# Optimization experiments

Measured on AMD Instinct MI355X. Metric: run time of the kernel, lower is better.

Reference implementation:

```python
"""One inference step of a 2-layer hybrid decoder trunk with Hymba-style parallel head groups.

Each layer: sandwich RMSNorm around (i) a token-mixing sub-layer whose single combined input
projection feeds four parallel mixers (multi-scale causal pooling | Conformer convolution module |
chunked causal spatial-gating MLP | short gated convolution), concatenated into one output
projection, and (ii) a dense squared-ReLU MLP. Prompt and sample requests share all weights.

Inputs:
  x_prompt    (BATCH, SEQ, D_MODEL)          positions 0..SEQ-1 (new sequences)
  x_sample    (DEC_BATCH, DEC_SEQ, D_MODEL)  positions PAST_LEN..PAST_LEN+DEC_SEQ-1
  state_pool  (DEPTH, DEC_BATCH, POOL_BUF, GROUP_WIDTH)       last 15 pooling-mixer input rows
  state_conv  (DEPTH, DEC_BATCH, CONV_WIDTH-1, GROUP_WIDTH)   last 30 GLU outputs (depthwise conv input)
  state_short (DEPTH, DEC_BATCH, SHORT_WIDTH-1, GROUP_WIDTH)  last 2 gated rows C*h (short conv input)
  weights with a leading DEPTH axis.
Returns the tuple
  (y_prompt (BATCH, SEQ, D_MODEL),
   y_sample (DEC_BATCH, DEC_SEQ, D_MODEL),
   new_pool_prompt  (DEPTH, BATCH, 15, 256),      new_pool_sample  (DEPTH, DEC_BATCH, 15, 256),
   new_conv_prompt  (DEPTH, BATCH, 30, 256),      new_conv_sample  (DEPTH, DEC_BATCH, 30, 256),
   new_short_prompt (DEPTH, BATCH, 2, 256),       new_short_sample (DEPTH, DEC_BATCH, 2, 256),
   chunk_v_sample   (DEPTH, DEC_BATCH, DEC_SEQ, 256))  normalised v rows opening the new 128-chunk
"""
import jax, jax.numpy as jnp
from jax import lax

D_MODEL = 1024
BATCH = 8
SEQ = 2048
DEPTH = 2
DEC_BATCH = 128
DEC_SEQ = 4
PAST_LEN = 16384

MIX_WIDTH = D_MODEL
N_MIXERS = 4
GROUP_WIDTH = MIX_WIDTH // N_MIXERS
N_SUB = 4
SUB_DIM = GROUP_WIDTH // N_SUB
POOL_WINDOWS = (2, 4, 8, 16)
POOL_BUF = max(POOL_WINDOWS) - 1
CONV_WIDTH = 31
SHORT_WIDTH = 3
CHUNK = 128
D_FF = 4 * D_MODEL
EPS = 1e-6
IN_WIDTH = GROUP_WIDTH * (1 + 2 + 2 + 3)


def rms_norm(x, g):
    xf = x.astype(jnp.float32)
    y = xf * lax.rsqrt(jnp.mean(xf * xf, axis=-1, keepdims=True) + EPS)
    return (y * g.astype(jnp.float32)).astype(x.dtype)


def layer_norm(x, g, b):
    xf = x.astype(jnp.float32)
    mu = jnp.mean(xf, axis=-1, keepdims=True)
    xc = xf - mu
    var = jnp.mean(xc * xc, axis=-1, keepdims=True)
    y = xc * lax.rsqrt(var + EPS) * g.astype(jnp.float32) + b.astype(jnp.float32)
    return y.astype(x.dtype)


def causal_depthwise_conv(x, buf, w):
    """x (B,T,C), buf (B,K-1,C) previous inputs, w (K,C); y[t] = sum_k w[k] * in[t-K+1+k]."""
    ext = jnp.concatenate([buf.astype(x.dtype), x], axis=1)
    k = w.shape[0]
    y = lax.conv_general_dilated(ext, w.astype(ext.dtype)[:, None, :], window_strides=(1,),
                                 padding="VALID", dimension_numbers=("NWC", "WIO", "NWC"),
                                 feature_group_count=x.shape[-1])
    return y, ext[:, ext.shape[1] - (k - 1):]


def pool_mixer(a, buf, pos0, w_pool, scale):
    """Multi-scale trailing mean pooling minus identity, per-group linear map, per-channel scale.
    a (B,T,256), buf (B,15,256), w_pool (4,64,64), scale (256,)."""
    bn, t, _ = a.shape
    p = POOL_BUF
    ext = jnp.concatenate([buf.astype(jnp.float32), a.astype(jnp.float32)], axis=1)
    cs = jnp.concatenate([jnp.zeros((bn, 1, GROUP_WIDTH), jnp.float32),
                          jnp.cumsum(ext, axis=1)], axis=1)
    pos = pos0 + jnp.arange(t)
    cur = ext[:, p:]
    outs = []
    for gi, w in enumerate(POOL_WINDOWS):
        sl = slice(gi * SUB_DIM, (gi + 1) * SUB_DIM)
        win_sum = cs[:, p + 1:p + 1 + t, sl] - cs[:, p + 1 - w:p + 1 - w + t, sl]
        cnt = jnp.minimum(w, pos + 1).astype(jnp.float32)[None, :, None]
        outs.append(win_sum / cnt - cur[..., sl])
    d = jnp.stack(outs, axis=2)
    y = jnp.einsum("btgc,gcd->btgd", d, w_pool.astype(jnp.float32)).reshape(bn, t, GROUP_WIDTH)
    y = y * scale.astype(jnp.float32)
    return y.astype(a.dtype), ext[:, ext.shape[1] - p:].astype(a.dtype)


def conformer_conv(z, buf, conv_w, conv_b, ln_g, ln_b):
    """GLU -> causal depthwise conv (31) -> per-head LayerNorm -> swish. z (B,T,512)."""
    p, gate = jnp.split(z, 2, axis=-1)
    g = p * jax.nn.sigmoid(gate)
    c, new_buf = causal_depthwise_conv(g, buf, conv_w)
    c = c + conv_b
    bn, t, _ = c.shape
    c = layer_norm(c.reshape(bn, t, N_SUB, SUB_DIM), ln_g.reshape(N_SUB, SUB_DIM),
                   ln_b.reshape(N_SUB, SUB_DIM))
    return jax.nn.silu(c).reshape(bn, t, GROUP_WIDTH), new_buf


def chunk_spatial_gating(z, ln_g, ln_b, w_s, b_s):
    """u * (W_s v + b) within 128-aligned chunks, W_s lower-triangular per head. z (B,T,512).
    The first local row is a chunk start (positions 0 and PAST_LEN are multiples of CHUNK)."""
    bn, t, _ = z.shape
    u, v = jnp.split(z, 2, axis=-1)
    v = layer_norm(v.reshape(bn, t, N_SUB, SUB_DIM), ln_g.reshape(N_SUB, SUB_DIM),
                   ln_b.reshape(N_SUB, SUB_DIM))
    n_chunks = -(-t // CHUNK)
    pad = n_chunks * CHUNK - t
    vp = jnp.pad(v, ((0, 0), (0, pad), (0, 0), (0, 0))).reshape(bn, n_chunks, CHUNK, N_SUB, SUB_DIM)
    mask = jnp.tril(jnp.ones((CHUNK, CHUNK), dtype=bool))
    w_causal = jnp.where(mask[None], w_s, jnp.zeros((), w_s.dtype))
    s = jnp.einsum("hts,bnshd->bnthd", w_causal, vp) + jnp.transpose(b_s)[None, None, :, :, None]
    s = s.reshape(bn, n_chunks * CHUNK, N_SUB, SUB_DIM)[:, :t].reshape(bn, t, GROUP_WIDTH)
    return u * s, v.reshape(bn, t, GROUP_WIDTH)


def short_gated_conv(z, buf, w):
    """B * conv3(C * h), z (B,T,768) = [B | C | h]."""
    bg, cg, h = jnp.split(z, 3, axis=-1)
    c, new_buf = causal_depthwise_conv(cg * h, buf, w)
    return bg * c, new_buf


def decoder_layer(x, pos0, pool_buf, conv_buf, short_buf, g_mix_pre, g_mix_post, g_ffn_pre,
                  g_ffn_post, w_in, w_out, w_pool, pool_scale, conv_w, conv_b, conv_ln_g,
                  conv_ln_b, sgu_ln_g, sgu_ln_b, sgu_w, sgu_b, short_w, w_up, w_down):
    gw = GROUP_WIDTH
    h = rms_norm(x, g_mix_pre)
    z = h @ w_in
    y_a, nb_pool = pool_mixer(z[..., :gw], pool_buf, pos0, w_pool, pool_scale)
    y_b, nb_conv = conformer_conv(z[..., gw:3 * gw], conv_buf, conv_w, conv_b, conv_ln_g, conv_ln_b)
    y_c, v_rows = chunk_spatial_gating(z[..., 3 * gw:5 * gw], sgu_ln_g, sgu_ln_b, sgu_w, sgu_b)
    y_d, nb_short = short_gated_conv(z[..., 5 * gw:], short_buf, short_w)
    o = jnp.concatenate([y_a, y_b, y_c, y_d], axis=-1) @ w_out
    x = x + rms_norm(o, g_mix_post)
    f = rms_norm(x, g_ffn_pre)
    f = jnp.square(jax.nn.relu(f @ w_up)) @ w_down
    x = x + rms_norm(f, g_ffn_post)
    return x, nb_pool, nb_conv, nb_short, v_rows


def setup_inputs(seed: int = 0) -> dict:
    key = jax.random.key(seed)
    ks = jax.random.split(key, 24)

    def nrm(k, shape, scale):
        return jax.random.normal(k, shape, jnp.float32) * scale

    return {
        "x_prompt": nrm(ks[0], (BATCH, SEQ, D_MODEL), 1.0),
        "x_sample": nrm(ks[1], (DEC_BATCH, DEC_SEQ, D_MODEL), 1.0),
        "state_pool": nrm(ks[2], (DEPTH, DEC_BATCH, POOL_BUF, GROUP_WIDTH), 1.0),
        "state_conv": nrm(ks[3], (DEPTH, DEC_BATCH, CONV_WIDTH - 1, GROUP_WIDTH), 0.5),
        "state_short": nrm(ks[4], (DEPTH, DEC_BATCH, SHORT_WIDTH - 1, GROUP_WIDTH), 1.0),
        "norm_mix_pre": 1.0 + nrm(ks[5], (DEPTH, D_MODEL), 0.1),
        "norm_mix_post": 1.0 + nrm(ks[6], (DEPTH, D_MODEL), 0.1),
        "norm_ffn_pre": 1.0 + nrm(ks[7], (DEPTH, D_MODEL), 0.1),
        "norm_ffn_post": 1.0 + nrm(ks[8], (DEPTH, D_MODEL), 0.1),
        "w_in": nrm(ks[9], (DEPTH, D_MODEL, IN_WIDTH), D_MODEL ** -0.5),
        "w_out": nrm(ks[10], (DEPTH, MIX_WIDTH, D_MODEL), MIX_WIDTH ** -0.5),
        "w_pool": nrm(ks[11], (DEPTH, N_SUB, SUB_DIM, SUB_DIM), SUB_DIM ** -0.5),
        "pool_scale": 1.0 + nrm(ks[12], (DEPTH, GROUP_WIDTH), 0.1),
        "conv_w": nrm(ks[13], (DEPTH, CONV_WIDTH, GROUP_WIDTH), CONV_WIDTH ** -0.5),
        "conv_b": nrm(ks[14], (DEPTH, GROUP_WIDTH), 0.01),
        "conv_ln_g": 1.0 + nrm(ks[15], (DEPTH, GROUP_WIDTH), 0.1),
        "conv_ln_b": nrm(ks[16], (DEPTH, GROUP_WIDTH), 0.01),
        "sgu_ln_g": 1.0 + nrm(ks[17], (DEPTH, GROUP_WIDTH), 0.1),
        "sgu_ln_b": nrm(ks[18], (DEPTH, GROUP_WIDTH), 0.01),
        "sgu_w": nrm(ks[19], (DEPTH, N_SUB, CHUNK, CHUNK), CHUNK ** -0.5),
        "sgu_b": 1.0 + nrm(ks[20], (DEPTH, N_SUB, CHUNK), 0.1),
        "short_w": nrm(ks[21], (DEPTH, SHORT_WIDTH, GROUP_WIDTH), SHORT_WIDTH ** -0.5),
        "w_ffn_up": nrm(ks[22], (DEPTH, D_MODEL, D_FF), D_MODEL ** -0.5),
        "w_ffn_down": nrm(ks[23], (DEPTH, D_FF, D_MODEL), D_FF ** -0.5),
    }


def reference(x_prompt, x_sample, state_pool, state_conv, state_short, norm_mix_pre,
              norm_mix_post, norm_ffn_pre, norm_ffn_post, w_in, w_out, w_pool, pool_scale,
              conv_w, conv_b, conv_ln_g, conv_ln_b, sgu_ln_g, sgu_ln_b, sgu_w, sgu_b, short_w,
              w_ffn_up, w_ffn_down):
    bp = x_prompt.shape[0]
    yp = x_prompt
    ys = x_sample
    pool_p, pool_s, conv_p, conv_s, short_p, short_s, v_s = [], [], [], [], [], [], []
    for l in range(DEPTH):
        params = (norm_mix_pre[l], norm_mix_post[l], norm_ffn_pre[l], norm_ffn_post[l], w_in[l],
                  w_out[l], w_pool[l], pool_scale[l], conv_w[l], conv_b[l], conv_ln_g[l],
                  conv_ln_b[l], sgu_ln_g[l], sgu_ln_b[l], sgu_w[l], sgu_b[l], short_w[l],
                  w_ffn_up[l], w_ffn_down[l])
        yp, pa, pb, pd, _ = decoder_layer(
            yp, 0,
            jnp.zeros((bp, POOL_BUF, GROUP_WIDTH), yp.dtype),
            jnp.zeros((bp, CONV_WIDTH - 1, GROUP_WIDTH), yp.dtype),
            jnp.zeros((bp, SHORT_WIDTH - 1, GROUP_WIDTH), yp.dtype),
            *params)
        ys, sa, sb, sd, sv = decoder_layer(ys, PAST_LEN, state_pool[l], state_conv[l],
                                           state_short[l], *params)
        pool_p.append(pa); pool_s.append(sa)
        conv_p.append(pb); conv_s.append(sb)
        short_p.append(pd); short_s.append(sd)
        v_s.append(sv)
    return (yp, ys, jnp.stack(pool_p), jnp.stack(pool_s), jnp.stack(conv_p), jnp.stack(conv_s),
            jnp.stack(short_p), jnp.stack(short_s), jnp.stack(v_s))
```

## Files before the change

### kernel.hip

```cpp
#include <hip/hip_runtime.h>
#include <hip/hip_cooperative_groups.h>
#include <cstdio>
#include <cstdint>
namespace pg8 {
#define PG8_LAS __attribute__((address_space(3)))
typedef unsigned short bf16_t;
typedef short bf16x8 __attribute__((ext_vector_type(8)));
typedef float f32x4 __attribute__((ext_vector_type(4)));
typedef unsigned u32x4 __attribute__((ext_vector_type(4)));
constexpr int BM = 256, BK = 64, HALF = 128, HTB = HALF * BK * 2  , STAGE_BYTES = 8 * HTB, NXCD = 8, WGM = 8;

__host__ __device__ __forceinline__ int lds_byte(int r, int c) { const int st = (r >> 4) * 2 + (c >> 5), rr = r & 15, cc = c & 31, ob = rr * 64 + cc * 2; return st * 1024 + (ob ^ (((ob >> 9) & 1) << 5)); }
__host__ __device__ __forceinline__ void stage_rc(int b, int& R, int& C) { const int st = b / 1024, sb = b % 1024, swz = sb ^ (((sb >> 9) & 1) << 5); R = (st >> 1) * 16 + swz / 64; C = (st & 1) * 32 + (swz % 64) / 2; }
__host__ __device__ __forceinline__ int perm32(int rho) { const int n = rho >> 4, i = rho & 15; return 8 * (i >> 2) + 4 * n + (i & 3); }

struct Unit { int pm, pn; };
struct Gemm { const bf16_t* A; const bf16_t* Bt; int M, N, K; };

struct StaticOrder {
    int nM, nN, nwg, G, c;
    __host__ __device__ void init(int M, int N, int G_, int c_) { nM = M / BM; nN = N / BM; nwg = nM * nN; G = G_; c = c_; }
    __host__ __device__ bool next(int i, Unit& u) const {
        const long L = (long)i * G + c; if (L >= nwg) return false;
        int wgid = (int)L; { const int q = nwg / NXCD, r = nwg % NXCD, xcd = wgid % NXCD, off = wgid / NXCD; wgid = (xcd < r ? xcd * (q + 1) : r * (q + 1) + (xcd - r) * q) + off; }
        const int nig = WGM * nN, gid = wgid / nig, fm = gid * WGM, gsz = (nM - fm) < WGM ? (nM - fm) : WGM;
        u.pm = fm + ((wgid % nig) % gsz); u.pn = (wgid % nig) / gsz; return true;
    }
    __device__ __forceinline__ void a_ready(const Unit&) const {}
    __device__ __forceinline__ void done(const Unit&) const {}
};

__device__ __forceinline__ unsigned cvt_pk_bf16(float lo, float hi) { unsigned r; asm volatile("v_cvt_pk_bf16_f32 %0, %1, %2" : "=v"(r) : "v"(lo), "v"(hi)); return r; }
__device__ __forceinline__ float relu_sq(float x) { float r; asm volatile("v_max_f32 %0, 0, %1" : "=v"(r) : "v"(x)); return r * r; }
__device__ __forceinline__ void st16_wt(void* p, u32x4 v) { asm volatile("global_store_dwordx4 %0, %1, off sc1" :: "v"(p), "v"(v) : "memory"); }
template <int ACT  > struct EpiBf16 {
    static constexpr bool PERM = true, AFTER_DRAIN = false;
    bf16_t* O; int ldc;
    __device__ __forceinline__ void operator()(const f32x4 (&acc)[2][2][4][2], const Unit& u, int wr, int wc, int fr, int fq) const {
        const int row0 = u.pm * BM + wr * 64 + fr; const int col0 = u.pn * BM + wc * 32 + 8 * fq;
#pragma unroll
        for (int ai = 0; ai < 2; ++ai)
#pragma unroll
            for (int m = 0; m < 4; ++m) { bf16_t* rowp = O + (size_t)(row0 + ai * HALF + m * 16) * ldc + col0;
#pragma unroll
                for (int bj = 0; bj < 2; ++bj) { f32x4 v0 = acc[ai][bj][m][0], v1 = acc[ai][bj][m][1];
                    if (ACT == 1) {
#pragma unroll
                        for (int e = 0; e < 4; ++e) { v0[e] = relu_sq(v0[e]); v1[e] = relu_sq(v1[e]); } }
                    u32x4 w; w.x = cvt_pk_bf16(v0[0], v0[1]); w.y = cvt_pk_bf16(v0[2], v0[3]); w.z = cvt_pk_bf16(v1[0], v1[1]); w.w = cvt_pk_bf16(v1[2], v1[3]);
                    *(u32x4*)(rowp + bj * HALF) = w; } }
    }
};

template <class Epi, class Sched, bool ALIGN_EPI = false, bool SP2 = false>
__device__ __forceinline__ void gemm_phase(PG8_LAS unsigned char* lds, const Gemm g, const Sched& S, const Epi& E, const int tid) {
    const int wid = __builtin_amdgcn_readfirstlane(tid >> 6), lane = tid & 63, wr = wid >> 2, wc = wid & 3, fr = lane & 15, fq = lane >> 4;
    const int K = g.K, nt = K / BK;
    unsigned voffA[2], voffB[2];
#pragma unroll
    for (int i = 0; i < 2; ++i) { int R, C; stage_rc(tid * 16 + i * 8192, R, C); const int Rb = Epi::PERM ? ((R & ~31) + perm32(R & 31)) : R;
        voffA[i] = (unsigned)(R * K + C) * 2u; voffB[i] = (unsigned)(Rb * K + C) * 2u; }
    const size_t kstep = (size_t)(BK * 2);
    const size_t hstep = (size_t)HALF * K * 2;
    const size_t tstep = 2 * hstep;
    const unsigned ldsw = (unsigned)wid * 1024u;
    const int aoff = lds_byte(wr * 64 + fr, fq * 8), boff = lds_byte(wc * 32 + fr, fq * 8);
#define PG8_SA(b, h) (((b) * 2 + (h)) * HTB)
#define PG8_SB(b, h) ((4 + (b) * 2 + (h)) * HTB)
#define PG8_STAGE(bufoff, gbase, voff) do { _Pragma("unroll") for (int _i = 0; _i < 2; ++_i) \
        __builtin_amdgcn_global_load_lds((const unsigned*)((const char*)(gbase) + (voff)[_i]), (PG8_LAS unsigned*)(lds + (bufoff) + ldsw + _i * 8192), 16, 0, 0); } while (0)
#define PG8_LDA(dst, b, h) do { _Pragma("unroll") for (int m = 0; m < 4; ++m) _Pragma("unroll") for (int k = 0; k < 2; ++k) dst[m][k] = *(const PG8_LAS bf16x8*)(lds + PG8_SA(b, h) + aoff + m * 2048 + k * 1024); } while (0)
#define PG8_LDB(dst, b, h) do { _Pragma("unroll") for (int n = 0; n < 2; ++n) _Pragma("unroll") for (int k = 0; k < 2; ++k) dst[n][k] = *(const PG8_LAS bf16x8*)(lds + PG8_SB(b, h) + boff + n * 2048 + k * 1024); } while (0)
#define PG8_MMA(ai, bj, At, Bt) do { __builtin_amdgcn_s_setprio(1); _Pragma("unroll") for (int m = 0; m < 4; ++m) _Pragma("unroll") for (int n = 0; n < 2; ++n) _Pragma("unroll") for (int k = 0; k < 2; ++k) \
        acc[ai][bj][m][n] = __builtin_amdgcn_mfma_f32_16x16x32_bf16(Bt[n][k], At[m][k], acc[ai][bj][m][n], 0, 0, 0); __builtin_amdgcn_s_setprio(0); } while (0)
#define PG8_WAIT_V(n) asm volatile("s_waitcnt vmcnt(" #n ")" ::: "memory")
#define PG8_WAIT_L(n) asm volatile("s_waitcnt lgkmcnt(" #n ")" ::: "memory")
#define PG8_BAR __builtin_amdgcn_s_barrier()
#define PG8_SCHED __builtin_amdgcn_sched_barrier(0)
    Unit cur, nxt; int ui = 0;
    if (!S.next(0, cur)) return;
    f32x4 acc[2][2][4][2];
#pragma unroll
    for (int a = 0; a < 2; ++a)
#pragma unroll
        for (int b = 0; b < 2; ++b)
#pragma unroll
            for (int m = 0; m < 4; ++m)
#pragma unroll
                for (int n = 0; n < 2; ++n) acc[a][b][m][n] = (f32x4){0.f, 0.f, 0.f, 0.f};
    bf16x8 At[4][2], B0[2][2], B1[2][2];
    const char* cA = (const char*)g.A + (size_t)cur.pm * tstep; const char* cB = (const char*)g.Bt + (size_t)cur.pn * tstep;
    S.a_ready(cur);
    if constexpr (SP2) {
        PG8_STAGE(PG8_SB(0, 0), cB, voffB); PG8_STAGE(PG8_SB(0, 1), cB + hstep, voffB); PG8_STAGE(PG8_SA(0, 0), cA, voffA); PG8_STAGE(PG8_SA(0, 1), cA + hstep, voffA);
        if (wr == 1) PG8_BAR;
        PG8_WAIT_V(2); PG8_BAR;
        PG8_STAGE(PG8_SB(1, 0), cB + kstep, voffB); PG8_STAGE(PG8_SA(1, 0), cA + kstep, voffA); PG8_STAGE(PG8_SB(1, 1), cB + hstep + kstep, voffB);
        PG8_WAIT_V(6); PG8_BAR;
    } else {
        PG8_STAGE(PG8_SB(0, 0), cB, voffB); PG8_STAGE(PG8_SA(0, 0), cA, voffA); PG8_STAGE(PG8_SB(0, 1), cB + hstep, voffB); PG8_STAGE(PG8_SA(0, 1), cA + hstep, voffA);
        if (wr == 1) PG8_BAR;
        PG8_WAIT_V(4); PG8_BAR;
        PG8_STAGE(PG8_SB(1, 0), cB + kstep, voffB); PG8_STAGE(PG8_SA(1, 0), cA + kstep, voffA); PG8_STAGE(PG8_SB(1, 1), cB + hstep + kstep, voffB);
        PG8_WAIT_V(6); PG8_BAR;
    }
    for (;;) {
        const bool has_next = S.next(ui + 1, nxt);
        const char* nA = has_next ? (const char*)g.A + (size_t)nxt.pm * tstep : cA; const char* nB = has_next ? (const char*)g.Bt + (size_t)nxt.pn * tstep : cB;
        for (int t = 0; t < nt; t += 2) {
            const bool last = (t == nt - 2);
            const char* a1 = cA + (size_t)(t + 1) * kstep;
            const char* a2 = last ? nA : cA + (size_t)(t + 2) * kstep; const char* b2 = last ? nB : cB + (size_t)(t + 2) * kstep;
            const char* a3 = a2 + kstep; const char* b3 = b2 + kstep;
            if (last && has_next) S.a_ready(nxt);
            if constexpr (SP2) {
            PG8_LDB(B0, 0, 0); PG8_LDB(B1, 0, 1); PG8_SCHED; PG8_LDA(At, 0, 0); PG8_STAGE(PG8_SA(1, 1), a1 + hstep, voffA);
            PG8_WAIT_V(8); PG8_WAIT_L(0); PG8_BAR; PG8_MMA(0, 0, At, B0); PG8_MMA(0, 1, At, B1); PG8_BAR; PG8_SCHED;
            PG8_LDA(At, 0, 1); PG8_STAGE(PG8_SB(0, 0), b2, voffB); PG8_STAGE(PG8_SB(0, 1), b2 + hstep, voffB); PG8_STAGE(PG8_SA(0, 0), a2, voffA);
            PG8_WAIT_V(8); PG8_WAIT_L(0); PG8_BAR; PG8_MMA(1, 0, At, B0); PG8_MMA(1, 1, At, B1); PG8_BAR; PG8_SCHED;
            PG8_LDB(B0, 1, 0); PG8_LDB(B1, 1, 1); PG8_SCHED; PG8_LDA(At, 1, 0); PG8_STAGE(PG8_SA(0, 1), a2 + hstep, voffA);
            PG8_WAIT_V(8); PG8_WAIT_L(0); PG8_BAR; PG8_MMA(0, 0, At, B0); PG8_MMA(0, 1, At, B1); PG8_BAR; PG8_SCHED;
            PG8_LDA(At, 1, 1); PG8_STAGE(PG8_SB(1, 0), b3, voffB); PG8_STAGE(PG8_SB(1, 1), b3 + hstep, voffB); PG8_STAGE(PG8_SA(1, 0), a3, voffA);
            PG8_WAIT_V(8); PG8_WAIT_L(0); PG8_BAR; PG8_MMA(1, 0, At, B0); PG8_MMA(1, 1, At, B1); PG8_BAR; PG8_SCHED;
            } else {
            PG8_LDB(B0, 0, 0); PG8_SCHED; PG8_LDA(At, 0, 0); PG8_STAGE(PG8_SA(1, 1), a1 + hstep, voffA);
            PG8_WAIT_L(8); PG8_BAR; PG8_WAIT_L(0); PG8_MMA(0, 0, At, B0); PG8_BAR; PG8_SCHED;
            PG8_LDB(B1, 0, 1); PG8_STAGE(PG8_SB(0, 0), b2, voffB);
            PG8_BAR; PG8_WAIT_L(0); PG8_MMA(0, 1, At, B1); PG8_BAR;
            PG8_LDA(At, 0, 1); PG8_STAGE(PG8_SA(0, 0), a2, voffA);
            PG8_BAR; PG8_WAIT_L(0); PG8_MMA(1, 0, At, B0); PG8_BAR; PG8_SCHED;
            PG8_STAGE(PG8_SB(0, 1), b2 + hstep, voffB);
            PG8_WAIT_V(6); PG8_BAR; PG8_MMA(1, 1, At, B1); PG8_BAR;
            PG8_LDB(B0, 1, 0); PG8_SCHED; PG8_LDA(At, 1, 0); PG8_STAGE(PG8_SA(0, 1), a2 + hstep, voffA);
            PG8_WAIT_L(8); PG8_BAR; PG8_WAIT_L(0); PG8_MMA(0, 0, At, B0); PG8_BAR; PG8_SCHED;
            PG8_LDB(B1, 1, 1); PG8_STAGE(PG8_SB(1, 0), b3, voffB);
            PG8_BAR; PG8_WAIT_L(0); PG8_MMA(0, 1, At, B1); PG8_BAR;
            PG8_LDA(At, 1, 1); PG8_STAGE(PG8_SA(1, 0), a3, voffA);
            PG8_BAR; PG8_WAIT_L(0); PG8_MMA(1, 0, At, B0); PG8_BAR; PG8_SCHED;
            PG8_STAGE(PG8_SB(1, 1), b3 + hstep, voffB);
            PG8_WAIT_V(6); PG8_BAR; PG8_MMA(1, 1, At, B1); PG8_BAR;
            }
        }
        if constexpr (ALIGN_EPI) { if (wr == 0) PG8_BAR; }
        if constexpr (!Epi::AFTER_DRAIN) { E(acc, cur, wr, wc, fr, fq); S.done(cur); }
        if (!has_next) break;
#pragma unroll
        for (int a = 0; a < 2; ++a)
#pragma unroll
            for (int b = 0; b < 2; ++b)
#pragma unroll
                for (int m = 0; m < 4; ++m)
#pragma unroll
                    for (int n = 0; n < 2; ++n) acc[a][b][m][n] = (f32x4){0.f, 0.f, 0.f, 0.f};
        cur = nxt; cA = nA; cB = nB; ++ui;
        if constexpr (ALIGN_EPI) { if (wr == 1) PG8_BAR; }
    }
    PG8_WAIT_V(0);
    if constexpr (!ALIGN_EPI) { if (wr == 0) PG8_BAR; }
    PG8_BAR;
    if constexpr (Epi::AFTER_DRAIN) { E.fused(acc, cur, wr, wc, fr, fq, lds, wid, lane); S.done(cur); }
#undef PG8_SA
#undef PG8_SB
#undef PG8_STAGE
#undef PG8_LDA
#undef PG8_LDB
#undef PG8_MMA
#undef PG8_WAIT_V
#undef PG8_WAIT_L
#undef PG8_BAR
#undef PG8_SCHED
}
}

namespace cg = cooperative_groups;
#define LAS __attribute__((address_space(3)))
typedef unsigned short bf16;
typedef unsigned v4u __attribute__((ext_vector_type(4)));
typedef unsigned v2u __attribute__((ext_vector_type(2)));
typedef float f32x4 __attribute__((ext_vector_type(4)));
typedef short bf16x8 __attribute__((ext_vector_type(8)));

constexpr int NWAVES = 8;
constexpr int DM = 1024, FF = 4096, INW = 2048, GW = 256;
constexpr int ZP = INW + 64;
constexpr int MP = 16384, MS = 512, MT = MP + MS;
constexpr int SEQ = 2048, NBP = 8, NSB = 128, ST = 4, DEPTH = 2;
constexpr float EPS = 1e-6f;
constexpr size_t MiB = 1u << 20;
constexpr size_t WS_SGUW = 1 * MiB;
constexpr size_t WS_W = 2 * MiB, W_LAYER = 22 * MiB, W_IN = 0, W_OUT = 4 * MiB, W_UP = 6 * MiB, W_DN = 14 * MiB;
constexpr size_t WS_XN = 46 * MiB, WS_O = 79 * MiB, WS_H = 112 * MiB, WS_Z = 112 * MiB, WS_CAT = 182 * MiB, WS_X = 244 * MiB  , WS_END = 246 * MiB;
constexpr int CW_SEAM = 4096, SEAM_BANK = 4096;
constexpr int LDS_BYTES = 147456;
constexpr int MISC_OFF = LDS_BYTES - 256;
constexpr size_t WS_CTL = 0, CTL_ZERO_BYTES = 128 * 1024;
constexpr int WAVE_SCR = 17408;
constexpr size_t OUT_Y = 0;
constexpr size_t OUT_POOL_P = (size_t)MT * DM;
constexpr size_t OUT_POOL_S = OUT_POOL_P + (size_t)DEPTH * NBP * 15 * GW;
constexpr size_t OUT_CONV_P = OUT_POOL_S + (size_t)DEPTH * NSB * 15 * GW;
constexpr size_t OUT_CONV_S = OUT_CONV_P + (size_t)DEPTH * NBP * 30 * GW;
constexpr size_t OUT_SHORT_P = OUT_CONV_S + (size_t)DEPTH * NSB * 30 * GW;
constexpr size_t OUT_SHORT_S = OUT_SHORT_P + (size_t)DEPTH * NBP * 2 * GW;
constexpr size_t OUT_V_S = OUT_SHORT_S + (size_t)DEPTH * NSB * 2 * GW;
constexpr size_t OUT_END = OUT_V_S + (size_t)DEPTH * NSB * ST * GW;

__device__ __forceinline__ float bf2f(bf16 b) { return __uint_as_float(((unsigned)b) << 16); }
__device__ __forceinline__ unsigned f2bf(float f) { unsigned u = __float_as_uint(f); return (u + 0x7fffu + ((u >> 16) & 1u)) >> 16; }
__device__ __forceinline__ unsigned pk2(float lo, float hi) { return f2bf(lo) | (f2bf(hi) << 16); }
template <int CTRL, int ROWMASK> __device__ __forceinline__ float dpp_get(float v) { return __int_as_float(__builtin_amdgcn_update_dpp(0, __float_as_int(v), CTRL, ROWMASK, 0xF, false)); }
__device__ __forceinline__ float sum8(float v) { v += dpp_get<0xB1, 0xF>(v); v += dpp_get<0x4E, 0xF>(v); v += dpp_get<0x141, 0xF>(v); return v; }
__device__ __forceinline__ float wave_sum(float v) {
    v = sum8(v); v += dpp_get<0x140, 0xF>(v); v += dpp_get<0x142, 0xA>(v); v += dpp_get<0x143, 0xC>(v);
    return __int_as_float(__builtin_amdgcn_readlane(__float_as_int(v), 63));
}
__device__ __forceinline__ void unpack8(const v4u w, float (&f)[8]) {
    f[0] = __uint_as_float(w.x << 16); f[1] = __uint_as_float(w.x & 0xffff0000u); f[2] = __uint_as_float(w.y << 16); f[3] = __uint_as_float(w.y & 0xffff0000u);
    f[4] = __uint_as_float(w.z << 16); f[5] = __uint_as_float(w.z & 0xffff0000u); f[6] = __uint_as_float(w.w << 16); f[7] = __uint_as_float(w.w & 0xffff0000u); }
__device__ __forceinline__ v4u pack8(const float (&f)[8]) { v4u w; w.x = pg8::cvt_pk_bf16(f[0], f[1]); w.y = pg8::cvt_pk_bf16(f[2], f[3]); w.z = pg8::cvt_pk_bf16(f[4], f[5]); w.w = pg8::cvt_pk_bf16(f[6], f[7]); return w; }
__device__ __forceinline__ v4u ld16(const bf16* p) { return *(const v4u*)p; }
__device__ __forceinline__ float sigm(float x) { return __builtin_amdgcn_rcpf(1.f + __builtin_amdgcn_exp2f(-1.44269504f * x)); }
#define LDS_WAIT() asm volatile("s_waitcnt lgkmcnt(0)" ::: "memory")

__device__ __forceinline__ void transpose_item(const float* __restrict__ W, int K, int N, bf16* __restrict__ WT, const float* __restrict__ gk, LAS float* scr, int item, int lane) {
    const int nblk = N / 32, kb = item / nblk, nb = item % nblk, k0 = 64 * kb, n0 = 32 * nb;
#pragma unroll 8
    for (int i = 0; i < 32; ++i) { const int kk = 2 * i + (lane >> 5); float v = W[(size_t)(k0 + kk) * N + n0 + (lane & 31)]; if (gk) v *= gk[k0 + kk]; scr[kk * 33 + (lane & 31)] = v; }
    LDS_WAIT();
    const int c = lane & 7;
#pragma unroll
    for (int j = 0; j < 4; ++j) { const int n = (lane >> 3) + 8 * j; const LAS float* s = scr + (8 * c) * 33 + n;
        v4u o; o.x = pk2(s[0 * 33], s[1 * 33]); o.y = pk2(s[2 * 33], s[3 * 33]); o.z = pk2(s[4 * 33], s[5 * 33]); o.w = pk2(s[6 * 33], s[7 * 33]);
        *(v4u*)(WT + (size_t)(n0 + n) * K + k0 + 8 * c) = o; }
    LDS_WAIT();
}
struct TrDesc { const float* W; bf16* WT; const float* gk; int K, N, k0, n0; };
__device__ __forceinline__ void tr_load(float (&v)[32], const TrDesc& d, int lane) {
    const float* p = d.W + (size_t)(d.k0 + (lane >> 5)) * d.N + d.n0 + (lane & 31);
#pragma unroll
    for (int i = 0; i < 32; ++i) v[i] = p[(size_t)(2 * i) * d.N];
}
__device__ __forceinline__ void tr_store(const float (&v)[32], const TrDesc& d, LAS float* scr, int lane) {
#pragma unroll
    for (int i = 0; i < 32; ++i) { const int kk = 2 * i + (lane >> 5); float x = v[i]; if (d.gk) x *= d.gk[d.k0 + kk]; scr[kk * 33 + (lane & 31)] = x; }
    LDS_WAIT();
    const int c = lane & 7;
#pragma unroll
    for (int j = 0; j < 4; ++j) { const int n = (lane >> 3) + 8 * j; const LAS float* s = scr + (8 * c) * 33 + n;
        v4u o; o.x = pg8::cvt_pk_bf16(s[0 * 33], s[1 * 33]); o.y = pg8::cvt_pk_bf16(s[2 * 33], s[3 * 33]); o.z = pg8::cvt_pk_bf16(s[4 * 33], s[5 * 33]); o.w = pg8::cvt_pk_bf16(s[6 * 33], s[7 * 33]);
        *(v4u*)(d.WT + (size_t)(d.n0 + n) * d.K + d.k0 + 8 * c) = o; }
    LDS_WAIT();
}
__device__ __forceinline__ void fold_item(const float* __restrict__ W, bf16* __restrict__ WT, const float* __restrict__ wp, const float* __restrict__ ps, LAS float* scr, int item, int lane) {
    const int K = DM, N = DM; const int nblk = N / 32, g = item / nblk, nb = item % nblk, k0 = 64 * g, n0 = 32 * nb;
    LAS float* scr2 = scr + 64 * 33;
#pragma unroll 8
    for (int i = 0; i < 32; ++i) { const int kk = 2 * i + (lane >> 5); scr[kk * 33 + (lane & 31)] = W[(size_t)(k0 + kk) * N + n0 + (lane & 31)] * ps[k0 + kk]; }
    LDS_WAIT();
    const int n = lane & 31;
    for (int i = 0; i < 32; ++i) { const int kk = 2 * i + (lane >> 5); const float* wr = wp + (size_t)(g * 64 + kk) * 64; float a = 0.f;
#pragma unroll 16
        for (int d = 0; d < 64; ++d) a += wr[d] * scr[d * 33 + n];
        scr2[kk * 33 + n] = a; }
    LDS_WAIT();
    const int c = lane & 7;
#pragma unroll
    for (int j = 0; j < 4; ++j) { const int nn = (lane >> 3) + 8 * j; const LAS float* s = scr2 + (8 * c) * 33 + nn;
        v4u o; o.x = pk2(s[0 * 33], s[1 * 33]); o.y = pk2(s[2 * 33], s[3 * 33]); o.z = pk2(s[4 * 33], s[5 * 33]); o.w = pk2(s[6 * 33], s[7 * 33]);
        *(v4u*)(WT + (size_t)(n0 + nn) * K + k0 + 8 * c) = o; }
    LDS_WAIT();
}
__device__ __forceinline__ void rms_row_to_bf16(const float* __restrict__ xrow, bf16* __restrict__ orow, int lane) {
    const f32x4* xr = (const f32x4*)xrow + lane;
    f32x4 v[4]; float s = 0.f;
#pragma unroll
    for (int j = 0; j < 4; ++j) { v[j] = xr[64 * j]; s += (v[j].x * v[j].x + v[j].y * v[j].y) + (v[j].z * v[j].z + v[j].w * v[j].w); }
    const float rstd = rsqrtf(wave_sum(s) * (1.f / DM) + EPS);
    v2u* o8 = (v2u*)orow + lane;
#pragma unroll
    for (int j = 0; j < 4; ++j) { v2u o; o.x = pk2(v[j].x * rstd, v[j].y * rstd); o.y = pk2(v[j].z * rstd, v[j].w * rstd); o8[64 * j] = o; }
}
struct EwRow { f32x4 x[4]; v2u o[4]; };
__device__ __forceinline__ void ew_load(EwRow& r, const float* __restrict__ xrow, const bf16* __restrict__ orow, int lane) {
    const f32x4* xr = (const f32x4*)xrow + lane; const v2u* orr = (const v2u*)orow + lane;
#pragma unroll
    for (int j = 0; j < 4; ++j) { r.x[j] = xr[64 * j]; r.o[j] = orr[64 * j]; }
}
__device__ __forceinline__ void ew_finish(EwRow& r, const f32x4 (&gg)[4], float* __restrict__ Xrow, bf16* __restrict__ xnrow, bool write_xn, int lane) {
    f32x4 o[4]; float so = 0.f;
#pragma unroll
    for (int j = 0; j < 4; ++j) { const v2u w = r.o[j];
        o[j].x = __uint_as_float(w.x << 16); o[j].y = __uint_as_float(w.x & 0xffff0000u); o[j].z = __uint_as_float(w.y << 16); o[j].w = __uint_as_float(w.y & 0xffff0000u);
        so += (o[j].x * o[j].x + o[j].y * o[j].y) + (o[j].z * o[j].z + o[j].w * o[j].w); }
    const float rs = rsqrtf(wave_sum(so) * (1.f / DM) + EPS); float s1 = 0.f;
    f32x4* Xr = (f32x4*)Xrow + lane;
#pragma unroll
    for (int j = 0; j < 4; ++j) { f32x4 x = r.x[j] + o[j] * rs * gg[j]; r.x[j] = x; s1 += (x.x * x.x + x.y * x.y) + (x.z * x.z + x.w * x.w); Xr[64 * j] = x; }
    if (write_xn) { const float r1 = rsqrtf(wave_sum(s1) * (1.f / DM) + EPS); v2u* o8 = (v2u*)xnrow + lane;
#pragma unroll
        for (int j = 0; j < 4; ++j) { v2u w; w.x = pg8::cvt_pk_bf16(r.x[j].x * r1, r.x[j].y * r1); w.y = pg8::cvt_pk_bf16(r.x[j].z * r1, r.x[j].w * r1); o8[64 * j] = w; } }
}

template <bool SAMPLE>
__device__ __forceinline__ void pool_unit(const bf16* __restrict__ Z, bf16* __restrict__ CAT, const float* __restrict__ state, float* __restrict__ newp,
                                          int seq, int t0, int nrows, int g, int lane) {
    const int c = g * 64 + lane, w = 2 << g;
    const size_t rowbase = SAMPLE ? (size_t)MP + (size_t)seq * ST : (size_t)seq * SEQ;
    const bf16* zc = Z + rowbase * ZP + c;
    const float* st = state + (size_t)seq * 15 * GW + c;
#define POOL_A(e) ((e) >= 0 ? bf2f(zc[(size_t)(e) * ZP]) : (SAMPLE ? st[(15 + (e)) * GW] : 0.f))
    float S = 0.f;
    for (int j = 1; j < w; ++j) S += POOL_A(t0 - j);
#pragma unroll 4
    for (int t = t0; t < t0 + nrows; ++t) {
        const float a = POOL_A(t); S += a;
        const float cnt = SAMPLE ? (float)w : (float)(t + 1 < w ? t + 1 : w);
        CAT[(rowbase + t) * DM + c] = (bf16)f2bf(S / cnt - a);
        const int e = t - w + 1; S -= POOL_A(e);
    }
    const int T = SAMPLE ? ST : SEQ;
    if (t0 + nrows == T) {
        for (int j = 0; j < 15; ++j) { const int e = T - 15 + j; newp[((size_t)seq * 15 + j) * GW + c] = POOL_A(e); }
    }
#undef POOL_A
}
template <bool SAMPLE>
__device__ __forceinline__ void short_unit(const bf16* __restrict__ Z, bf16* __restrict__ CAT, const float* __restrict__ state, float* __restrict__ news,
                                           const float* __restrict__ sw, int seq, int t0, int nrows, int h, int lane) {
    const int c = h * 64 + lane;
    const size_t rowbase = SAMPLE ? (size_t)MP + (size_t)seq * ST : (size_t)seq * SEQ;
    const bf16* zc = Z + rowbase * ZP + c;
    const float* st = state + (size_t)seq * 2 * GW + c;
    const float w0 = sw[c], w1 = sw[GW + c], w2 = sw[2 * GW + c];
#define SH_E(e) ((e) >= 0 ? bf2f(zc[(size_t)(e) * ZP + 1536]) * bf2f(zc[(size_t)(e) * ZP + 1792]) : (SAMPLE ? st[(2 + (e)) * GW] : 0.f))
    float e2 = SH_E(t0 - 2), e1 = SH_E(t0 - 1);
#pragma unroll 4
    for (int t = t0; t < t0 + nrows; ++t) {
        const float e0 = SH_E(t); const float bg = bf2f(zc[(size_t)t * ZP + 1280]);
        CAT[(rowbase + t) * DM + 768 + c] = (bf16)f2bf(bg * (w0 * e2 + w1 * e1 + w2 * e0));
        e2 = e1; e1 = e0;
    }
    const int T = SAMPLE ? ST : SEQ;
    if (t0 + nrows == T) { news[((size_t)seq * 2 + 0) * GW + c] = e2; news[((size_t)seq * 2 + 1) * GW + c] = e1; }
#undef SH_E
}
template <bool SAMPLE>
__device__ __forceinline__ void conv_unit(const bf16* __restrict__ Z, bf16* __restrict__ CAT, const float* __restrict__ state, float* __restrict__ newc,
                                          const float* __restrict__ cw, const float* __restrict__ cb, const float* __restrict__ lg, const float* __restrict__ lb,
                                          int seq, int t0, int nrows, int h, LAS float* gL, int lane) {
    const int c = h * 64 + lane;
    const size_t rowbase = SAMPLE ? (size_t)MP + (size_t)seq * ST : (size_t)seq * SEQ;
    const bf16* zc = Z + rowbase * ZP + c;
    bf16* oc = CAT + rowbase * DM + 256 + c;
    const int T = SAMPLE ? ST : SEQ;
    const bool last = (t0 + nrows == T);
    const int nin = nrows + 30;
#pragma unroll 4
    for (int r = 0; r < nin; ++r) { const int s = t0 - 30 + r; float gs = 0.f;
        if (s >= 0) { const unsigned off = (unsigned)s * ZP; const float p = bf2f(zc[off + 256]), gt = bf2f(zc[off + 512]); gs = p * sigm(gt); }
        else if (SAMPLE) gs = state[((size_t)seq * 30 + 30 + s) * GW + c];
        if (last && s >= T - 30) newc[((size_t)seq * 30 + (s - (T - 30))) * GW + c] = gs;
        gL[r * 64 + lane] = gs; }
    LDS_WAIT();
    float wk[31];
#pragma unroll
    for (int k = 0; k < 31; ++k) wk[k] = cw[k * GW + c];
    const float bias = cb[c], gg = lg[c], bb = lb[c];
#pragma unroll 1
    for (int tq = 0; tq < nrows; tq += 4) {
        float acc[4] = {bias, bias, bias, bias};
#pragma unroll
        for (int r = 0; r < 34; ++r) { const float gv = gL[(tq + r) * 64 + lane];
#pragma unroll
            for (int q = 0; q < 4; ++q) { const int k = r - q; if (k >= 0 && k <= 30) acc[q] += wk[k] * gv; } }
#pragma unroll
        for (int q = 0; q < 4; ++q) { const float cv = acc[q];
            const float mean = wave_sum(cv) * (1.f / 64.f); const float d = cv - mean;
            const float var = wave_sum(d * d) * (1.f / 64.f);
            const float y = d * rsqrtf(var + EPS) * gg + bb;
            oc[(unsigned)(t0 + tq + q) * DM] = (bf16)f2bf(y * sigm(y)); }
    }
    LDS_WAIT();
}
template <int W>
__device__ __forceinline__ void pool_unit_p(const bf16* __restrict__ Z, bf16* __restrict__ CAT, float* __restrict__ newp, int seq, int t0, int g, int lane) {
    const int rr = lane >> 3, cg = lane & 7, c0 = g * 64 + cg * 8, tb = t0 + rr * 8;
    const size_t rowbase = (size_t)seq * SEQ;
    const bf16* zb = Z + (rowbase + tb) * ZP + c0;
    v4u raw[W + 7];
#pragma unroll
    for (int j = 0; j < W + 7; ++j) { const int dj = j - (W - 1); raw[j] = (tb + dj >= 0) ? ld16(zb + (long)dj * ZP) : (v4u){0u, 0u, 0u, 0u}; }
    float S[8];
#pragma unroll
    for (int i = 0; i < 8; ++i) S[i] = 0.f;
#pragma unroll
    for (int j = 0; j < W - 1; ++j) { float f[8]; unpack8(raw[j], f);
#pragma unroll
        for (int i = 0; i < 8; ++i) S[i] += f[i]; }
    bf16* ob = CAT + (rowbase + tb) * DM + c0;
    const bool lastseg = (t0 + 64 == SEQ);
#pragma unroll
    for (int j = 0; j < 8; ++j) { float a[8], o[8], od[8]; unpack8(raw[j + W - 1], a); unpack8(raw[j], od);
        const int t = tb + j; const float inv = 1.f / (float)(t + 1 < W ? t + 1 : W);
#pragma unroll
        for (int i = 0; i < 8; ++i) { S[i] += a[i]; o[i] = S[i] * inv - a[i]; S[i] -= od[i]; }
        *(v4u*)(ob + j * DM) = pack8(o);
        if (lastseg && t >= SEQ - 15) { float* np = newp + ((size_t)seq * 15 + (t - (SEQ - 15))) * GW + c0; *(f32x4*)np = (f32x4){a[0], a[1], a[2], a[3]}; *(f32x4*)(np + 4) = (f32x4){a[4], a[5], a[6], a[7]}; }
    }
}
__device__ __forceinline__ void short_unit_p(const bf16* __restrict__ Z, bf16* __restrict__ CAT, float* __restrict__ news, const float* __restrict__ sw, int seq, int t0, int h, int lane) {
    const int rr = lane >> 3, cg = lane & 7, c0 = h * 64 + cg * 8, tb = t0 + rr * 8;
    const size_t rowbase = (size_t)seq * SEQ;
    const bf16* zb = Z + (rowbase + tb) * ZP + c0;
    v4u Bv[8], Cv[10], Hv[10];
#pragma unroll
    for (int j = 0; j < 10; ++j) { const int dj = j - 2; const bool ok = (tb + dj >= 0);
        Cv[j] = ok ? ld16(zb + (long)dj * ZP + 1536) : (v4u){0u, 0u, 0u, 0u}; Hv[j] = ok ? ld16(zb + (long)dj * ZP + 1792) : (v4u){0u, 0u, 0u, 0u};
        if (j >= 2) Bv[j - 2] = ld16(zb + (long)dj * ZP + 1280); }
    float w0[8], w1[8], w2[8];
#pragma unroll
    for (int i = 0; i < 8; ++i) { w0[i] = sw[c0 + i]; w1[i] = sw[GW + c0 + i]; w2[i] = sw[2 * GW + c0 + i]; }
    float e2[8], e1[8];
    { float c[8], hh[8]; unpack8(Cv[0], c); unpack8(Hv[0], hh);
#pragma unroll
      for (int i = 0; i < 8; ++i) e2[i] = c[i] * hh[i];
      unpack8(Cv[1], c); unpack8(Hv[1], hh);
#pragma unroll
      for (int i = 0; i < 8; ++i) e1[i] = c[i] * hh[i]; }
    bf16* ob = CAT + (rowbase + tb) * DM + 768 + c0;
#pragma unroll
    for (int j = 0; j < 8; ++j) { float c[8], hh[8], b[8], o[8]; unpack8(Cv[j + 2], c); unpack8(Hv[j + 2], hh); unpack8(Bv[j], b);
#pragma unroll
        for (int i = 0; i < 8; ++i) { const float e0 = c[i] * hh[i]; o[i] = b[i] * (w0[i] * e2[i] + w1[i] * e1[i] + w2[i] * e0); e2[i] = e1[i]; e1[i] = e0; }
        *(v4u*)(ob + j * DM) = pack8(o); }
    if (t0 + 64 == SEQ && rr == 7) { float* np = news + (size_t)seq * 2 * GW + c0;
        *(f32x4*)np = (f32x4){e2[0], e2[1], e2[2], e2[3]}; *(f32x4*)(np + 4) = (f32x4){e2[4], e2[5], e2[6], e2[7]};
        *(f32x4*)(np + GW) = (f32x4){e1[0], e1[1], e1[2], e1[3]}; *(f32x4*)(np + GW + 4) = (f32x4){e1[4], e1[5], e1[6], e1[7]}; }
}
__device__ __forceinline__ void conv_unit_p(const bf16* __restrict__ Z, bf16* __restrict__ CAT, float* __restrict__ newc,
                                            const float* __restrict__ cw, const float* __restrict__ cb, const float* __restrict__ lg, const float* __restrict__ lb,
                                            int seq, int t0, int h, LAS float* gL, int lane) {
    const int rr = lane >> 3, cg = lane & 7, c0 = h * 64 + cg * 8;
    const size_t rowbase = (size_t)seq * SEQ;
    const bool last = (t0 + 32 == SEQ);
    { v4u pv[8], gv[8];
#pragma unroll
      for (int j = 0; j < 8; ++j) { const int r = 8 * j + rr, sx = t0 - 30 + r; const bool ok = (sx >= 0 && r < 62);
          const bf16* zp = Z + (rowbase + (ok ? sx : 0)) * ZP + c0;
          pv[j] = ok ? ld16(zp + 256) : (v4u){0u, 0u, 0u, 0u}; gv[j] = ok ? ld16(zp + 512) : (v4u){0u, 0u, 0u, 0u}; }
#pragma unroll
      for (int j = 0; j < 8; ++j) { const int r = 8 * j + rr, sx = t0 - 30 + r; float p[8], gt[8]; unpack8(pv[j], p); unpack8(gv[j], gt);
#pragma unroll
          for (int i = 0; i < 8; ++i) p[i] = p[i] * sigm(gt[i]);
          if (r < 62) { *(LAS f32x4*)(gL + r * 64 + cg * 8) = (f32x4){p[0], p[1], p[2], p[3]}; *(LAS f32x4*)(gL + r * 64 + cg * 8 + 4) = (f32x4){p[4], p[5], p[6], p[7]}; }
          if (last && sx >= SEQ - 30 && r < 62) { float* np = newc + ((size_t)seq * 30 + (sx - (SEQ - 30))) * GW + c0; *(f32x4*)np = (f32x4){p[0], p[1], p[2], p[3]}; *(f32x4*)(np + 4) = (f32x4){p[4], p[5], p[6], p[7]}; } }
    }
    LDS_WAIT();
    const int c = h * 64 + lane;
    float wk[31];
#pragma unroll
    for (int k = 0; k < 31; ++k) wk[k] = cw[k * GW + c];
    const float bias = cb[c];
#pragma unroll 1
    for (int tq = 0; tq < 32; tq += 4) {
        float acc[4] = {bias, bias, bias, bias};
#pragma unroll
        for (int r = 0; r < 34; ++r) { const float gvv = gL[(tq + r) * 64 + lane];
#pragma unroll
            for (int q = 0; q < 4; ++q) { const int k = r - q; if (k >= 0 && k <= 30) acc[q] += wk[k] * gvv; } }
        LDS_WAIT();
#pragma unroll
        for (int q = 0; q < 4; ++q) gL[(tq + q) * 64 + lane] = acc[q];
    }
    LDS_WAIT();
    float gg[8], bb[8];
#pragma unroll
    for (int i = 0; i < 8; ++i) { gg[i] = lg[c0 + i]; bb[i] = lb[c0 + i]; }
    bf16* ob = CAT + (rowbase + t0) * DM + 256 + c0;
#pragma unroll
    for (int j = 0; j < 4; ++j) { const int r = 8 * j + rr; const f32x4 a = *(const LAS f32x4*)(gL + r * 64 + cg * 8), b = *(const LAS f32x4*)(gL + r * 64 + cg * 8 + 4);
        float x[8] = {a[0], a[1], a[2], a[3], b[0], b[1], b[2], b[3]};
        const float mean = sum8(((x[0] + x[1]) + (x[2] + x[3])) + ((x[4] + x[5]) + (x[6] + x[7]))) * (1.f / 64.f);
        float q = 0.f;
#pragma unroll
        for (int i = 0; i < 8; ++i) { x[i] -= mean; q += x[i] * x[i]; }
        const float rstd = rsqrtf(sum8(q) * (1.f / 64.f) + EPS);
#pragma unroll
        for (int i = 0; i < 8; ++i) { const float yy = x[i] * rstd * gg[i] + bb[i]; x[i] = yy * sigm(yy); }
        *(v4u*)(ob + r * DM) = pack8(x); }
    LDS_WAIT();
}
__device__ __forceinline__ int sgu_swz(int c, int chunk) { return (chunk ^ ((c & 15) ^ (c >> 4))) << 3; }
__device__ __forceinline__ void sgu_unit(const bf16* __restrict__ Z, bf16* __restrict__ CAT, const bf16* __restrict__ Wb, const float* __restrict__ lg, const float* __restrict__ lb,
                                         const float* __restrict__ sb, int chunk, int h, LAS bf16* vT, int lane) {
    const size_t r0 = (size_t)chunk * 128;
    { const int rr = lane >> 3, cg = lane & 7, c0 = h * 64 + cg * 8;
      float gg[8], bb[8];
#pragma unroll
      for (int i = 0; i < 8; ++i) { gg[i] = lg[c0 + i]; bb[i] = lb[c0 + i]; }
#pragma unroll 1
      for (int jh = 0; jh < 16; jh += 8) {
          v4u raw[8];
#pragma unroll
          for (int j = 0; j < 8; ++j) raw[j] = ld16(Z + (r0 + 8 * (jh + j) + rr) * ZP + 1024 + c0);
#pragma unroll
          for (int j = 0; j < 8; ++j) { float x[8]; unpack8(raw[j], x);
              float sm = ((x[0] + x[1]) + (x[2] + x[3])) + ((x[4] + x[5]) + (x[6] + x[7])); const float mean = sum8(sm) * (1.f / 64.f);
              float q = 0.f;
#pragma unroll
              for (int i = 0; i < 8; ++i) { x[i] -= mean; q += x[i] * x[i]; }
              const float rstd = rsqrtf(sum8(q) * (1.f / 64.f) + EPS);
#pragma unroll
              for (int i = 0; i < 8; ++i) { const int cl = cg * 8 + i; vT[cl * 128 + sgu_swz(cl, jh + j) + rr] = (bf16)f2bf(x[i] * rstd * gg[i] + bb[i]); } }
      }
    }
    LDS_WAIT();
    const int fr = lane & 15, fq = lane >> 4;
    bf16x8 wf[8][4];
#pragma unroll
    for (int mt = 0; mt < 8; ++mt)
#pragma unroll
        for (int ks = 0; ks < 4; ++ks) if (ks * 32 <= mt * 16 + 15) wf[mt][ks] = *(const bf16x8*)(Wb + ((size_t)(h * 128 + mt * 16 + fr) * 128 + ks * 32 + fq * 8));
#pragma unroll
    for (int mt = 0; mt < 8; ++mt) {
        f32x4 acc[4];
#pragma unroll
        for (int nt = 0; nt < 4; ++nt) acc[nt] = (f32x4){0.f, 0.f, 0.f, 0.f};
        const int t = mt * 16 + fr;
        v2u uv[4];
#pragma unroll
        for (int nt = 0; nt < 4; ++nt) uv[nt] = *(const v2u*)(Z + (r0 + t) * ZP + 768 + h * 64 + nt * 16 + 4 * fq);
        const float bt = sb[h * 128 + t];
#pragma unroll
        for (int ks = 0; ks < 4; ++ks) if (ks * 32 <= mt * 16 + 15) {
#pragma unroll
            for (int nt = 0; nt < 4; ++nt) { const int cl = nt * 16 + fr; const bf16x8 vf = *(const LAS bf16x8*)(vT + cl * 128 + sgu_swz(cl, ks * 4 + fq));
                acc[nt] = __builtin_amdgcn_mfma_f32_16x16x32_bf16(vf, wf[mt][ks], acc[nt], 0, 0, 0); }
        }
#pragma unroll
        for (int nt = 0; nt < 4; ++nt) { const float u0 = __uint_as_float(uv[nt].x << 16), u1 = __uint_as_float(uv[nt].x & 0xffff0000u), u2 = __uint_as_float(uv[nt].y << 16), u3 = __uint_as_float(uv[nt].y & 0xffff0000u);
            v2u w; w.x = pg8::cvt_pk_bf16(u0 * (acc[nt][0] + bt), u1 * (acc[nt][1] + bt)); w.y = pg8::cvt_pk_bf16(u2 * (acc[nt][2] + bt), u3 * (acc[nt][3] + bt));
            *(v2u*)(CAT + (r0 + t) * DM + 512 + h * 64 + nt * 16 + 4 * fq) = w; }
    }
    LDS_WAIT();
}
__device__ __forceinline__ void sgu_sample_unit(const bf16* __restrict__ Z, bf16* __restrict__ CAT, const float* __restrict__ Wf, const float* __restrict__ lg, const float* __restrict__ lb,
                                                const float* __restrict__ sb, float* __restrict__ vout, int seq, int h, int lane) {
    const int c = h * 64 + lane; const size_t rowbase = (size_t)MP + (size_t)seq * ST;
    const float gg = lg[c], bb = lb[c];
    float vn[ST];
#pragma unroll
    for (int t = 0; t < ST; ++t) { const float v = bf2f(Z[(rowbase + t) * ZP + 1024 + c]); const float mean = wave_sum(v) * (1.f / 64.f); const float d = v - mean; const float var = wave_sum(d * d) * (1.f / 64.f);
        vn[t] = d * rsqrtf(var + EPS) * gg + bb; vout[((size_t)seq * ST + t) * GW + c] = vn[t]; }
#pragma unroll
    for (int t = 0; t < ST; ++t) { float sv = sb[h * 128 + t];
#pragma unroll
        for (int s = 0; s <= t; ++s) sv += Wf[((size_t)h * 128 + t) * 128 + s] * vn[s];
        const float u = bf2f(Z[(rowbase + t) * ZP + 768 + c]);
        CAT[(rowbase + t) * DM + 512 + c] = (bf16)f2bf(u * sv); }
}

#define XB_TMO      128
#define XB_XCNT(j)  (256  + 64 * (j))
#define XB_XSUB(j)  (1280 + 64 * (j))
#define XB_XGEN(j)  (2304 + 64 * (j))
#define XB_TOP      3328
#define XB_TOPGEN   3392
#define XCD_BAR_WORDS 3456
#define XB_SPIN_CAP (1u << 18)

__device__ __forceinline__ unsigned xb_ld(unsigned* p)              { return __hip_atomic_load(p, __ATOMIC_RELAXED, __HIP_MEMORY_SCOPE_AGENT); }
__device__ __forceinline__ unsigned xb_add(unsigned* p, unsigned v) { return __hip_atomic_fetch_add(p, v, __ATOMIC_RELAXED, __HIP_MEMORY_SCOPE_AGENT); }
__device__ __forceinline__ unsigned xb_xcc_id() { return (unsigned)__builtin_amdgcn_s_getreg((3 << 11) | 20) & 0xFu; }
#define XB_SPIN(cond, bar) do { unsigned _sp = 0; while (cond) { __builtin_amdgcn_s_sleep(1); \
    if ((++_sp & 255u) == 0u) { if (xb_ld(&(bar)[XB_TMO])) break; if (_sp > XB_SPIN_CAP) { atomicAdd(&(bar)[XB_TMO], 1u); break; } } } } while (0)

struct XcdBarrier {
    unsigned* bar; unsigned x;
    volatile LAS unsigned* st;
};

__device__ __forceinline__ XcdBarrier xcd_barrier_post(unsigned* bar, volatile LAS unsigned* st) {
    XcdBarrier b; b.bar = bar; b.x = xb_xcc_id(); b.st = st;
    if (threadIdx.x == 0) (void)xb_add(&bar[XB_XCNT(b.x)], 1u);
    return b;
}
__device__ __forceinline__ void xcd_barrier_complete(unsigned* bar, unsigned x, unsigned& nloc, unsigned& nx) {
    const unsigned G = gridDim.x * gridDim.y * gridDim.z;
    unsigned sum, cnt, mine, sp = 0u;
    for (;;) {
        sum = 0u; cnt = 0u; mine = 0u;
#pragma unroll
        for (unsigned j = 0; j < 16; ++j) { const unsigned c = xb_ld(&bar[XB_XCNT(j)]); sum += c; cnt += (c > 0u) ? 1u : 0u; mine = (j == x) ? c : mine; }
        if (sum == G) break;
        __builtin_amdgcn_s_sleep(1);
        if ((++sp & 255u) == 0u) { if (xb_ld(&bar[XB_TMO])) break; if (sp > XB_SPIN_CAP) { atomicAdd(&bar[XB_TMO], 1u); break; } }
    }
    nloc = mine > 0u ? mine : 1u; nx = cnt > 0u ? cnt : 1u;
}

__device__ __forceinline__ void xcd_barrier(const XcdBarrier& b) {
    asm volatile("s_waitcnt vmcnt(0)" ::: "memory");
    __syncthreads();
    if (threadIdx.x == 0) {
        unsigned* bar = b.bar;
        __builtin_amdgcn_s_waitcnt(0);
        unsigned nloc = b.st[0], nx = b.st[1];
        if (nloc == 0u) { xcd_barrier_complete(bar, b.x, nloc, nx); b.st[0] = nloc; b.st[1] = nx; }
        const unsigned old = xb_add(&bar[XB_XSUB(b.x)], 1u);
        const unsigned gen = old / nloc;
        if (old + 1u == (gen + 1u) * nloc) {
            __builtin_amdgcn_fence(__ATOMIC_RELEASE, "agent");
            asm volatile("s_waitcnt vmcnt(0)" ::: "memory");
            const unsigned og = xb_add(&bar[XB_TOP], 1u);
            const unsigned tg = og / nx;
            if (og + 1u == (tg + 1u) * nx) xb_add(&bar[XB_TOPGEN], 1u);
            else XB_SPIN(xb_ld(&bar[XB_TOPGEN]) == tg, bar);
            __builtin_amdgcn_fence(__ATOMIC_ACQUIRE, "agent");
            xb_add(&bar[XB_XGEN(b.x)], 1u);
            asm volatile("s_waitcnt vmcnt(0)" ::: "memory");
        } else {
            XB_SPIN(xb_ld(&bar[XB_XGEN(b.x)]) == gen, bar);
            __builtin_amdgcn_fence(__ATOMIC_ACQUIRE, "agent");
            asm volatile("s_waitcnt vmcnt(0)" ::: "memory");
        }
    }
    __syncthreads();
}

template <int NT, int ACT, int K>
__device__ __forceinline__ void small_gemm_tile(LAS unsigned char* lds, const bf16* __restrict__ A, const bf16* __restrict__ Bt, bf16* __restrict__ O, int ldc, int m0, int n0, int tid) {
    constexpr int NC = 16 * NT, KW = K / 8, NCH = KW / 128;
    const int wave = __builtin_amdgcn_readfirstlane(tid >> 6), lane = tid & 63, fr = lane & 15, fq = lane >> 4;
    const bf16* ap = A + (size_t)(m0 + fr) * K + wave * KW + fq * 8;
    const bf16* bp = Bt + (size_t)(n0 + fr) * K + wave * KW + fq * 8;
    f32x4 acc[4][NT];
#pragma unroll
    for (int m = 0; m < 4; ++m)
#pragma unroll
        for (int n = 0; n < NT; ++n) acc[m][n] = (f32x4){0.f, 0.f, 0.f, 0.f};
    bf16x8 fa[4][4], fb[4][NT];
#pragma unroll
    for (int c = 0; c < NCH; ++c) {
#pragma unroll
        for (int s_ = 0; s_ < 4; ++s_) {
#pragma unroll
            for (int m = 0; m < 4; ++m) fa[s_][m] = *(const bf16x8*)(ap + (size_t)m * 16 * K + c * 128 + s_ * 32);
#pragma unroll
            for (int n = 0; n < NT; ++n) fb[s_][n] = *(const bf16x8*)(bp + (size_t)n * 16 * K + c * 128 + s_ * 32); }
        __builtin_amdgcn_sched_barrier(0);
#pragma unroll
        for (int s_ = 0; s_ < 4; ++s_)
#pragma unroll
            for (int m = 0; m < 4; ++m)
#pragma unroll
                for (int n = 0; n < NT; ++n) acc[m][n] = __builtin_amdgcn_mfma_f32_16x16x32_bf16(fa[s_][m], fb[s_][n], acc[m][n], 0, 0, 0);
        __builtin_amdgcn_sched_barrier(0);
    }
    LAS float* P = (LAS float*)lds + wave * (64 * NC);
#pragma unroll
    for (int m = 0; m < 4; ++m)
#pragma unroll
        for (int n = 0; n < NT; ++n)
#pragma unroll
            for (int i = 0; i < 4; ++i) P[(m * 16 + fq * 4 + i) * NC + n * 16 + fr] = acc[m][n][i];
    __syncthreads();
    constexpr int EPT = 64 * NC / 512;
    const int e0 = tid * EPT, row = e0 / NC, col = e0 % NC;
    float r[EPT];
#pragma unroll
    for (int j = 0; j < EPT; ++j) r[j] = 0.f;
#pragma unroll
    for (int w = 0; w < 8; ++w) { const LAS f32x4* q = (const LAS f32x4*)((LAS float*)lds + w * (64 * NC) + e0);
#pragma unroll
        for (int j = 0; j < EPT / 4; ++j) { const f32x4 v = q[j]; r[4 * j] += v[0]; r[4 * j + 1] += v[1]; r[4 * j + 2] += v[2]; r[4 * j + 3] += v[3]; } }
    if (ACT == 1) {
#pragma unroll
        for (int j = 0; j < EPT; ++j) { const float t = fmaxf(r[j], 0.f); r[j] = t * t; } }
    bf16* op = O + (size_t)(m0 + row) * ldc + n0 + col;
    if (EPT == 8) { v4u w; w.x = pk2(r[0], r[1]); w.y = pk2(r[2], r[3]); w.z = pk2(r[4 % EPT], r[5 % EPT]); w.w = pk2(r[6 % EPT], r[7 % EPT]); *(v4u*)op = w; }
    else { v2u w; w.x = pk2(r[0], r[1]); w.y = pk2(r[2], r[3]); *(v2u*)op = w; }
    __syncthreads();
}

#define SMALL_TN(j, ntn) ((((j) >> 8) * 32 + ((j) & 7) * 4 + (((j) >> 3) & 3)))
constexpr int NPH = 15;
#ifndef REP_PRO
#define REP_PRO 1
#endif
#ifndef REP_GEMM
#define REP_GEMM 1
#endif
#ifndef REP_MIX
#define REP_MIX 1
#endif
#ifndef REP_SYNC
#define REP_SYNC 1
#endif
struct Args { const float* in[24]; float* out; unsigned char* ws; int ph_lo, ph_hi; };
__global__ void __launch_bounds__(NWAVES * 64, 2) hybrid_fwd(Args args) {
    extern __shared__ __attribute__((aligned(16))) unsigned char lds_raw[];
    LAS unsigned char* lds = (LAS unsigned char*)lds_raw;
    volatile LAS unsigned* MISC = (volatile LAS unsigned*)(lds + MISC_OFF);
    if (threadIdx.x < 64) MISC[threadIdx.x] = 0u;
    __syncthreads();
    (void)xcd_barrier_post((unsigned*)(args.ws + WS_CTL), MISC + 8);
    for (int ph = args.ph_lo; ph < args.ph_hi;) {
        int tid = threadIdx.x; asm volatile("" : "+v"(tid));
        const int lane = tid & 63, wave = __builtin_amdgcn_readfirstlane(tid >> 6);
        const int G = gridDim.x; const int bx = blockIdx.x;
        unsigned char* ws = args.ws;
        if (ph == 0) {
            const int vcu = (G % 8 == 0) ? (bx % 8) * (G / 8) + bx / 8 : bx; const int gw = vcu * NWAVES + wave, NGW = G * NWAVES;
            LAS float* scr = (LAS float*)(lds + wave * WAVE_SCR);
            bf16* XN = (bf16*)(ws + WS_XN); bf16* SGW = (bf16*)(ws + WS_SGUW);
            constexpr int I_FOLD = 4 * (DM / 32), I_OUT = (DM / 64) * (DM / 32) - I_FOLD, I_IN = (DM / 64) * (INW / 32), I_UP = (DM / 64) * (FF / 32), I_DN = (FF / 64) * (DM / 32);
            constexpr int I_LAYER = I_OUT + I_IN + I_UP + I_DN, I_ALL = DEPTH * I_LAYER;
            for (int it = gw; it < DEPTH * I_FOLD; it += NGW) { const int l = it / I_FOLD, r = it % I_FOLD;
                fold_item(args.in[10] + (size_t)l * DM * DM, (bf16*)(ws + WS_W + (size_t)l * W_LAYER + W_OUT), args.in[11] + (size_t)l * 4 * 64 * 64, args.in[12] + (size_t)l * GW, scr, r, lane); }
#define TR_DECODE(it_, d_) do { const int l_ = (it_) / I_LAYER; int r_ = (it_) % I_LAYER; unsigned char* wl_ = ws + WS_W + (size_t)l_ * W_LAYER; int nblk_; \
                if (r_ < I_OUT) { r_ += I_FOLD; d_.W = args.in[10] + (size_t)l_ * DM * DM; d_.WT = (bf16*)(wl_ + W_OUT); d_.gk = nullptr; d_.K = DM; d_.N = DM; } \
                else if ((r_ -= I_OUT) < I_IN) { d_.W = args.in[9] + (size_t)l_ * DM * INW; d_.WT = (bf16*)(wl_ + W_IN); d_.gk = args.in[5] + (size_t)l_ * DM; d_.K = DM; d_.N = INW; } \
                else if ((r_ -= I_IN) < I_UP) { d_.W = args.in[22] + (size_t)l_ * DM * FF; d_.WT = (bf16*)(wl_ + W_UP); d_.gk = args.in[7] + (size_t)l_ * DM; d_.K = DM; d_.N = FF; } \
                else { r_ -= I_UP; d_.W = args.in[23] + (size_t)l_ * FF * DM; d_.WT = (bf16*)(wl_ + W_DN); d_.gk = nullptr; d_.K = FF; d_.N = DM; } \
                nblk_ = d_.N / 32; d_.k0 = 64 * (r_ / nblk_); d_.n0 = 32 * (r_ % nblk_); } while (0)
            { int it = NGW - 1 - gw;
              if (it < I_ALL) {
                TrDesc dc; TR_DECODE(it, dc);
                float va[32], vb[32];
                tr_load(va, dc, lane);
#pragma unroll 1
                for (;;) {
                    const int itn = it + NGW; const bool more = itn < I_ALL;
                    TrDesc dn; { const int q = more ? itn : it; TR_DECODE(q, dn); }
                    tr_load(vb, dn, lane);
                    tr_store(va, dc, scr, lane);
                    if (!more) break;
#pragma unroll
                    for (int i = 0; i < 32; ++i) va[i] = vb[i];
                    dc = dn; it = itn;
                }
              }
            }
#undef TR_DECODE
            for (int m = gw; m < MT; m += NGW) rms_row_to_bf16(m < MP ? args.in[0] + (size_t)m * DM : args.in[1] + (size_t)(m - MP) * DM, XN + (size_t)m * DM, lane);
            for (int e = bx * (NWAVES * 64) + tid; e < DEPTH * 4 * 128 * 128; e += G * NWAVES * 64) { const int t = (e >> 7) & 127, s = e & 127; SGW[e] = (bf16)(s <= t ? f2bf(args.in[19][e]) : 0u); }
        } else {
            const int l = (ph - 1) / 7, k = (ph - 1) - 7 * l;
            unsigned char* wl = ws + WS_W + (size_t)l * W_LAYER;
            if (k == 0 || k == 2 || k == 5) {
                const bf16* A = (const bf16*)(ws + (k == 0 ? WS_XN : k == 2 ? WS_CAT : WS_H));
                const bf16* Bt = (const bf16*)(wl + (k == 0 ? W_IN : k == 2 ? W_OUT : W_DN));
                bf16* O = (bf16*)(ws + (k == 0 ? WS_Z : WS_O));
                const int N = k == 0 ? INW : DM, K = k == 5 ? FF : DM;
                pg8::Gemm g{A, Bt, MP, N, K}; pg8::StaticOrder S; S.init(MP, N, G, bx);
                pg8::EpiBf16<0> E{O, k == 0 ? ZP : N};
                pg8::gemm_phase<pg8::EpiBf16<0>, pg8::StaticOrder, true, true>(lds, g, S, E, tid);
                if (k == 0) { for (int j = bx; j < (MS / 64) * (INW / 64); j += G) small_gemm_tile<4, 0, DM>(lds, A, Bt, O, ZP, MP + ((j >> 5) & 7) * 64, SMALL_TN(j, INW / 64) * 64, tid); }
                else { for (int j = bx; j < (MS / 64) * (DM / 32); j += G) { if (k == 2) small_gemm_tile<2, 0, DM>(lds, A, Bt, O, N, MP + ((j >> 5) & 7) * 64, SMALL_TN(j, DM / 32) * 32, tid); else small_gemm_tile<2, 0, FF>(lds, A, Bt, O, N, MP + ((j >> 5) & 7) * 64, SMALL_TN(j, DM / 32) * 32, tid); } }
            } else if (k == 4) {
                pg8::Gemm g{(const bf16*)(ws + WS_XN), (const bf16*)(wl + W_UP), MP, FF, DM}; pg8::StaticOrder S; S.init(MP, FF, G, bx);
                pg8::EpiBf16<1> E{(bf16*)(ws + WS_H), FF};
                pg8::gemm_phase<pg8::EpiBf16<1>, pg8::StaticOrder, true, true>(lds, g, S, E, tid);
                for (int j = bx; j < (MS / 64) * (FF / 64); j += G) small_gemm_tile<4, 1, DM>(lds, (const bf16*)(ws + WS_XN), (const bf16*)(wl + W_UP), (bf16*)(ws + WS_H), FF, MP + ((j >> 5) & 7) * 64, SMALL_TN(j, FF / 64) * 64, tid);
            } else if (k == 1) {
                const int vcu = (G % 8 == 0) ? (bx % 8) * (G / 8) + bx / 8 : bx; const int gw = vcu * NWAVES + wave, NGW = G * NWAVES;
                LAS float* scr = (LAS float*)(lds + wave * WAVE_SCR);
                const bf16* ZB = (const bf16*)(ws + WS_Z); bf16* CAT = (bf16*)(ws + WS_CAT); const bf16* SGW = (const bf16*)(ws + WS_SGUW) + (size_t)l * 4 * 128 * 128;
                float* out = args.out;
                constexpr int NU_SGU = 512, NU_CONV = 2048, NU_SEG = 1024, NU_SMP = 2048, NU = NU_SGU + NU_CONV + 2 * NU_SEG + NU_SMP;
#pragma unroll 1
                for (int ui = 0; ; ++ui) {
                    int u;
                    if (NGW != 2048) { u = ui * NGW + gw; if (u >= NU) break; }
                    else { if (ui >= 4) break;
                        if (gw < 512) { if (ui == 0) u = gw; else if (ui == 1) u = NU_SGU + 1536 + gw; else break; }
                        else { const int g5 = gw - 512; if (ui == 0) u = NU_SGU + g5; else { const int sidx = (ui - 1) * 1536 + g5; if (sidx >= 2 * NU_SEG + NU_SMP) break; u = NU_SGU + NU_CONV + sidx; } } }
                    int lane = tid & 63; asm volatile("" : "+v"(lane));
                    if (u < NU_SGU) { sgu_unit(ZB, CAT, SGW, args.in[17] + (size_t)l * GW, args.in[18] + (size_t)l * GW, args.in[20] + (size_t)l * 4 * 128, u >> 2, u & 3, (LAS bf16*)scr, lane); continue; }
                    int r = u - NU_SGU;
                    if (r < NU_CONV) { const int seg = r >> 2, h = r & 3, seq = seg >> 6, t0 = (seg & 63) * 32;
                        conv_unit_p(ZB, CAT, out + OUT_CONV_P + (size_t)l * NBP * 30 * GW, args.in[13] + (size_t)l * 31 * GW, args.in[14] + (size_t)l * GW, args.in[15] + (size_t)l * GW, args.in[16] + (size_t)l * GW, seq, t0, h, scr, lane);
                        continue; }
                    r -= NU_CONV;
                    if (r < 2 * NU_SEG) { const int ty = r / NU_SEG, q = r % NU_SEG, seg = q >> 2, h = q & 3, seq = seg >> 5, t0 = (seg & 31) * 64;
                        if (ty == 0) { float* np = out + OUT_POOL_P + (size_t)l * NBP * 15 * GW;
                            if (h == 0) pool_unit_p<2>(ZB, CAT, np, seq, t0, h, lane); else if (h == 1) pool_unit_p<4>(ZB, CAT, np, seq, t0, h, lane);
                            else if (h == 2) pool_unit_p<8>(ZB, CAT, np, seq, t0, h, lane); else pool_unit_p<16>(ZB, CAT, np, seq, t0, h, lane); }
                        else short_unit_p(ZB, CAT, out + OUT_SHORT_P + (size_t)l * NBP * 2 * GW, args.in[21] + (size_t)l * 3 * GW, seq, t0, h, lane);
                        continue; }
                    r -= 2 * NU_SEG;
                    { const int ty = r >> 9, q = r & 511, seq = q >> 2, h = q & 3;
                        if (ty == 0) conv_unit<true>(ZB, CAT, args.in[3] + (size_t)l * NSB * 30 * GW, out + OUT_CONV_S + (size_t)l * NSB * 30 * GW, args.in[13] + (size_t)l * 31 * GW, args.in[14] + (size_t)l * GW, args.in[15] + (size_t)l * GW, args.in[16] + (size_t)l * GW, seq, 0, ST, h, scr, lane);
                        else if (ty == 1) pool_unit<true>(ZB, CAT, args.in[2] + (size_t)l * NSB * 15 * GW, out + OUT_POOL_S + (size_t)l * NSB * 15 * GW, seq, 0, ST, h, lane);
                        else if (ty == 2) short_unit<true>(ZB, CAT, args.in[4] + (size_t)l * NSB * 2 * GW, out + OUT_SHORT_S + (size_t)l * NSB * 2 * GW, args.in[21] + (size_t)l * 3 * GW, seq, 0, ST, h, lane);
                        else sgu_sample_unit(ZB, CAT, args.in[19] + (size_t)l * 4 * 128 * 128, args.in[17] + (size_t)l * GW, args.in[18] + (size_t)l * GW, args.in[20] + (size_t)l * 4 * 128, out + OUT_V_S + (size_t)l * NSB * ST * GW, seq, h, lane); }
                }
            } else {
                const int vcu = (G % 8 == 0) ? (bx % 8) * (G / 8) + bx / 8 : bx; const int gw = vcu * NWAVES + wave, NGW = G * NWAVES;
                const float* g = args.in[k == 3 ? 6 : 8] + (size_t)l * DM;
                float* X = args.out; const bf16* OB = (const bf16*)(ws + WS_O); bf16* XN = (bf16*)(ws + WS_XN);
                const bool from_input = (l == 0 && k == 3), write_xn = !(l == DEPTH - 1 && k == 6);
                f32x4 gg[4];
#pragma unroll
                for (int j = 0; j < 4; ++j) gg[j] = ((const f32x4*)g + lane)[64 * j];
#define EW_XSRC(m) (from_input ? ((m) < MP ? args.in[0] + (size_t)(m) * DM : args.in[1] + (size_t)((m) - MP) * DM) : X + (size_t)(m) * DM)
                const int m_lo = 0;
#pragma unroll 1
                for (int m = m_lo + gw; m < MT; m += 2 * NGW) {
                    const int m2 = m + NGW; const bool two = m2 < MT;
                    EwRow ra, rb;
                    ew_load(ra, EW_XSRC(m), OB + (size_t)m * DM, lane);
                    { const int mc = two ? m2 : m; ew_load(rb, EW_XSRC(mc), OB + (size_t)mc * DM, lane); }
                    ew_finish(ra, gg, X + (size_t)m * DM, XN + (size_t)m * DM, write_xn, lane);
                    if (two) ew_finish(rb, gg, X + (size_t)m2 * DM, XN + (size_t)m2 * DM, write_xn, lane);
                }
#undef EW_XSRC
            }
        }
        ++ph;
        if (ph < args.ph_hi) {
            if (args.ph_lo < 0) cg::this_grid().sync();
            else { XcdBarrier b; b.bar = (unsigned*)(args.ws + WS_CTL); b.x = xb_xcc_id(); b.st = (volatile LAS unsigned*)(lds + MISC_OFF) + 8; xcd_barrier(b); }
        }
    }
}

#ifndef MK_N_LAUNCHES
#define MK_N_LAUNCHES 1
#endif
extern "C" void kernel_launch(void* const* d_in, const int* in_sizes, int n_in, void* d_out, int out_size, void* d_ws, size_t ws_size, hipStream_t stream) {
    static int grid = 0;
    if (grid == 0) {
        if (n_in != 24 || (size_t)out_size != OUT_END || ws_size < WS_END) { fprintf(stderr, "kernel_launch: unexpected shapes (n_in %d out %d ws %zu)\n", n_in, out_size, ws_size); grid = -1; return; }
        int dev = 0, cus = 0, per_cu = 0;
        if (hipGetDevice(&dev) != hipSuccess || hipDeviceGetAttribute(&cus, hipDeviceAttributeMultiprocessorCount, dev) != hipSuccess) { grid = -1; return; }
        if (hipFuncSetAttribute((const void*)hybrid_fwd, hipFuncAttributeMaxDynamicSharedMemorySize, LDS_BYTES) != hipSuccess) { fprintf(stderr, "kernel_launch: hipFuncSetAttribute failed\n"); grid = -1; return; }
        if (hipOccupancyMaxActiveBlocksPerMultiprocessor(&per_cu, (const void*)hybrid_fwd, NWAVES * 64, LDS_BYTES) != hipSuccess || per_cu < 1) per_cu = 1;
        (void)hipGetLastError();
        grid = cus * per_cu;
    }
    if (grid < 0) return;
    if (hipMemsetAsync((char*)d_ws + WS_CTL, 0, CTL_ZERO_BYTES, stream) != hipSuccess) { fprintf(stderr, "kernel_launch: hipMemsetAsync failed\n"); return; }
    Args a{};
    for (int i = 0; i < 24; ++i) a.in[i] = (const float*)d_in[i];
    a.out = (float*)d_out; a.ws = (unsigned char*)d_ws;
#if MK_N_LAUNCHES == 1
    a.ph_lo = 0; a.ph_hi = NPH;
    void* kargs[] = {&a};
    hipError_t e = hipLaunchCooperativeKernel((const void*)hybrid_fwd, dim3(grid), dim3(NWAVES * 64), kargs, LDS_BYTES, stream);
    if (e != hipSuccess) fprintf(stderr, "cooperative launch failed: %s (grid %d)\n", hipGetErrorString(e), grid);
#else
    for (int p = 0; p < NPH; ++p) { a.ph_lo = p; a.ph_hi = p + 1; hipLaunchKernelGGL(hybrid_fwd, dim3(grid), dim3(NWAVES * 64), LDS_BYTES, stream, a); }
#endif
}
```

Measured before the change: 1.117 ms.

## Add padded leading dimensions, bf16 residual stream, and pipelined small-GEMM K loop

```diff
diff --git a/kernel.hip b/kernel.hip
--- a/kernel.hip
+++ b/kernel.hip
@@ -8,6 +8,7 @@
 typedef short bf16x8 __attribute__((ext_vector_type(8)));
 typedef float f32x4 __attribute__((ext_vector_type(4)));
 typedef unsigned u32x4 __attribute__((ext_vector_type(4)));
+constexpr int KPAD = 64;
 constexpr int BM = 256, BK = 64, HALF = 128, HTB = HALF * BK * 2  , STAGE_BYTES = 8 * HTB, NXCD = 8, WGM = 8;
 
 __host__ __device__ __forceinline__ int lds_byte(int r, int c) { const int st = (r >> 4) * 2 + (c >> 5), rr = r & 15, cc = c & 31, ob = rr * 64 + cc * 2; return st * 1024 + (ob ^ (((ob >> 9) & 1) << 5)); }
@@ -15,7 +16,7 @@
 __host__ __device__ __forceinline__ int perm32(int rho) { const int n = rho >> 4, i = rho & 15; return 8 * (i >> 2) + 4 * n + (i & 3); }
 
 struct Unit { int pm, pn; };
-struct Gemm { const bf16_t* A; const bf16_t* Bt; int M, N, K; };
+struct Gemm { const bf16_t* A; const bf16_t* Bt; int M, N, K, lda, ldb; };
 
 struct StaticOrder {
     int nM, nN, nwg, G, c;
@@ -59,10 +60,10 @@
     unsigned voffA[2], voffB[2];
 #pragma unroll
     for (int i = 0; i < 2; ++i) { int R, C; stage_rc(tid * 16 + i * 8192, R, C); const int Rb = Epi::PERM ? ((R & ~31) + perm32(R & 31)) : R;
-        voffA[i] = (unsigned)(R * K + C) * 2u; voffB[i] = (unsigned)(Rb * K + C) * 2u; }
+        voffA[i] = (unsigned)(R * g.lda + C) * 2u; voffB[i] = (unsigned)(Rb * g.ldb + C) * 2u; }
     const size_t kstep = (size_t)(BK * 2);
-    const size_t hstep = (size_t)HALF * K * 2;
-    const size_t tstep = 2 * hstep;
+    const size_t hstepA = (size_t)HALF * g.lda * 2, hstepB = (size_t)HALF * g.ldb * 2;
+    const size_t tstepA = 2 * hstepA, tstepB = 2 * hstepB;
     const unsigned ldsw = (unsigned)wid * 1024u;
     const int aoff = lds_byte(wr * 64 + fr, fq * 8), boff = lds_byte(wc * 32 + fr, fq * 8);
 #define PG8_SA(b, h) (((b) * 2 + (h)) * HTB)
@@ -89,24 +90,24 @@
 #pragma unroll
                 for (int n = 0; n < 2; ++n) acc[a][b][m][n] = (f32x4){0.f, 0.f, 0.f, 0.f};
     bf16x8 At[4][2], B0[2][2], B1[2][2];
-    const char* cA = (const char*)g.A + (size_t)cur.pm * tstep; const char* cB = (const char*)g.Bt + (size_t)cur.pn * tstep;
+    const char* cA = (const char*)g.A + (size_t)cur.pm * tstepA; const char* cB = (const char*)g.Bt + (size_t)cur.pn * tstepB;
     S.a_ready(cur);
     if constexpr (SP2) {
-        PG8_STAGE(PG8_SB(0, 0), cB, voffB); PG8_STAGE(PG8_SB(0, 1), cB + hstep, voffB); PG8_STAGE(PG8_SA(0, 0), cA, voffA); PG8_STAGE(PG8_SA(0, 1), cA + hstep, voffA);
+        PG8_STAGE(PG8_SB(0, 0), cB, voffB); PG8_STAGE(PG8_SB(0, 1), cB + hstepB, voffB); PG8_STAGE(PG8_SA(0, 0), cA, voffA); PG8_STAGE(PG8_SA(0, 1), cA + hstepA, voffA);
         if (wr == 1) PG8_BAR;
         PG8_WAIT_V(2); PG8_BAR;
-        PG8_STAGE(PG8_SB(1, 0), cB + kstep, voffB); PG8_STAGE(PG8_SA(1, 0), cA + kstep, voffA); PG8_STAGE(PG8_SB(1, 1), cB + hstep + kstep, voffB);
+        PG8_STAGE(PG8_SB(1, 0), cB + kstep, voffB); PG8_STAGE(PG8_SA(1, 0), cA + kstep, voffA); PG8_STAGE(PG8_SB(1, 1), cB + hstepB + kstep, voffB);
         PG8_WAIT_V(6); PG8_BAR;
     } else {
-        PG8_STAGE(PG8_SB(0, 0), cB, voffB); PG8_STAGE(PG8_SA(0, 0), cA, voffA); PG8_STAGE(PG8_SB(0, 1), cB + hstep, voffB); PG8_STAGE(PG8_SA(0, 1), cA + hstep, voffA);
+        PG8_STAGE(PG8_SB(0, 0), cB, voffB); PG8_STAGE(PG8_SA(0, 0), cA, voffA); PG8_STAGE(PG8_SB(0, 1), cB + hstepB, voffB); PG8_STAGE(PG8_SA(0, 1), cA + hstepA, voffA);
         if (wr == 1) PG8_BAR;
         PG8_WAIT_V(4); PG8_BAR;
-        PG8_STAGE(PG8_SB(1, 0), cB + kstep, voffB); PG8_STAGE(PG8_SA(1, 0), cA + kstep, voffA); PG8_STAGE(PG8_SB(1, 1), cB + hstep + kstep, voffB);
+        PG8_STAGE(PG8_SB(1, 0), cB + kstep, voffB); PG8_STAGE(PG8_SA(1, 0), cA + kstep, voffA); PG8_STAGE(PG8_SB(1, 1), cB + hstepB + kstep, voffB);
         PG8_WAIT_V(6); PG8_BAR;
     }
     for (;;) {
         const bool has_next = S.next(ui + 1, nxt);
-        const char* nA = has_next ? (const char*)g.A + (size_t)nxt.pm * tstep : cA; const char* nB = has_next ? (const char*)g.Bt + (size_t)nxt.pn * tstep : cB;
+        const char* nA = has_next ? (const char*)g.A + (size_t)nxt.pm * tstepA : cA; const char* nB = has_next ? (const char*)g.Bt + (size_t)nxt.pn * tstepB : cB;
         for (int t = 0; t < nt; t += 2) {
             const bool last = (t == nt - 2);
             const char* a1 = cA + (size_t)(t + 1) * kstep;
@@ -114,30 +115,30 @@
             const char* a3 = a2 + kstep; const char* b3 = b2 + kstep;
             if (last && has_next) S.a_ready(nxt);
             if constexpr (SP2) {
-            PG8_LDB(B0, 0, 0); PG8_LDB(B1, 0, 1); PG8_SCHED; PG8_LDA(At, 0, 0); PG8_STAGE(PG8_SA(1, 1), a1 + hstep, voffA);
+            PG8_LDB(B0, 0, 0); PG8_LDB(B1, 0, 1); PG8_SCHED; PG8_LDA(At, 0, 0); PG8_STAGE(PG8_SA(1, 1), a1 + hstepA, voffA);
             PG8_WAIT_V(8); PG8_WAIT_L(0); PG8_BAR; PG8_MMA(0, 0, At, B0); PG8_MMA(0, 1, At, B1); PG8_BAR; PG8_SCHED;
-            PG8_LDA(At, 0, 1); PG8_STAGE(PG8_SB(0, 0), b2, voffB); PG8_STAGE(PG8_SB(0, 1), b2 + hstep, voffB); PG8_STAGE(PG8_SA(0, 0), a2, voffA);
+            PG8_LDA(At, 0, 1); PG8_STAGE(PG8_SB(0, 0), b2, voffB); PG8_STAGE(PG8_SB(0, 1), b2 + hstepB, voffB); PG8_STAGE(PG8_SA(0, 0), a2, voffA);
             PG8_WAIT_V(8); PG8_WAIT_L(0); PG8_BAR; PG8_MMA(1, 0, At, B0); PG8_MMA(1, 1, At, B1); PG8_BAR; PG8_SCHED;
-            PG8_LDB(B0, 1, 0); PG8_LDB(B1, 1, 1); PG8_SCHED; PG8_LDA(At, 1, 0); PG8_STAGE(PG8_SA(0, 1), a2 + hstep, voffA);
+            PG8_LDB(B0, 1, 0); PG8_LDB(B1, 1, 1); PG8_SCHED; PG8_LDA(At, 1, 0); PG8_STAGE(PG8_SA(0, 1), a2 + hstepA, voffA);
             PG8_WAIT_V(8); PG8_WAIT_L(0); PG8_BAR; PG8_MMA(0, 0, At, B0); PG8_MMA(0, 1, At, B1); PG8_BAR; PG8_SCHED;
-            PG8_LDA(At, 1, 1); PG8_STAGE(PG8_SB(1, 0), b3, voffB); PG8_STAGE(PG8_SB(1, 1), b3 + hstep, voffB); PG8_STAGE(PG8_SA(1, 0), a3, voffA);
+            PG8_LDA(At, 1, 1); PG8_STAGE(PG8_SB(1, 0), b3, voffB); PG8_STAGE(PG8_SB(1, 1), b3 + hstepB, voffB); PG8_STAGE(PG8_SA(1, 0), a3, voffA);
             PG8_WAIT_V(8); PG8_WAIT_L(0); PG8_BAR; PG8_MMA(1, 0, At, B0); PG8_MMA(1, 1, At, B1); PG8_BAR; PG8_SCHED;
             } else {
-            PG8_LDB(B0, 0, 0); PG8_SCHED; PG8_LDA(At, 0, 0); PG8_STAGE(PG8_SA(1, 1), a1 + hstep, voffA);
+            PG8_LDB(B0, 0, 0); PG8_SCHED; PG8_LDA(At, 0, 0); PG8_STAGE(PG8_SA(1, 1), a1 + hstepA, voffA);
             PG8_WAIT_L(8); PG8_BAR; PG8_WAIT_L(0); PG8_MMA(0, 0, At, B0); PG8_BAR; PG8_SCHED;
             PG8_LDB(B1, 0, 1); PG8_STAGE(PG8_SB(0, 0), b2, voffB);
             PG8_BAR; PG8_WAIT_L(0); PG8_MMA(0, 1, At, B1); PG8_BAR;
             PG8_LDA(At, 0, 1); PG8_STAGE(PG8_SA(0, 0), a2, voffA);
             PG8_BAR; PG8_WAIT_L(0); PG8_MMA(1, 0, At, B0); PG8_BAR; PG8_SCHED;
-            PG8_STAGE(PG8_SB(0, 1), b2 + hstep, voffB);
+            PG8_STAGE(PG8_SB(0, 1), b2 + hstepB, voffB);
             PG8_WAIT_V(6); PG8_BAR; PG8_MMA(1, 1, At, B1); PG8_BAR;
-            PG8_LDB(B0, 1, 0); PG8_SCHED; PG8_LDA(At, 1, 0); PG8_STAGE(PG8_SA(0, 1), a2 + hstep, voffA);
+            PG8_LDB(B0, 1, 0); PG8_SCHED; PG8_LDA(At, 1, 0); PG8_STAGE(PG8_SA(0, 1), a2 + hstepA, voffA);
             PG8_WAIT_L(8); PG8_BAR; PG8_WAIT_L(0); PG8_MMA(0, 0, At, B0); PG8_BAR; PG8_SCHED;
             PG8_LDB(B1, 1, 1); PG8_STAGE(PG8_SB(1, 0), b3, voffB);
             PG8_BAR; PG8_WAIT_L(0); PG8_MMA(0, 1, At, B1); PG8_BAR;
             PG8_LDA(At, 1, 1); PG8_STAGE(PG8_SA(1, 0), a3, voffA);
             PG8_BAR; PG8_WAIT_L(0); PG8_MMA(1, 0, At, B0); PG8_BAR; PG8_SCHED;
-            PG8_STAGE(PG8_SB(1, 1), b3 + hstep, voffB);
+            PG8_STAGE(PG8_SB(1, 1), b3 + hstepB, voffB);
             PG8_WAIT_V(6); PG8_BAR; PG8_MMA(1, 1, At, B1); PG8_BAR;
             }
         }
@@ -183,14 +184,29 @@
 constexpr int NWAVES = 8;
 constexpr int DM = 1024, FF = 4096, INW = 2048, GW = 256;
 constexpr int ZP = INW + 64;
+#ifndef HPAD
+#define HPAD 0
+#endif
+#ifndef WPAD
+#define WPAD 0
+#endif
+#ifndef APAD
+#define APAD 0
+#endif
+constexpr int DP = DM + APAD;
+#ifndef OPAD
+#define OPAD 0
+#endif
+constexpr int OP = DM + OPAD;
+constexpr int FP = FF + HPAD;
 constexpr int MP = 16384, MS = 512, MT = MP + MS;
 constexpr int SEQ = 2048, NBP = 8, NSB = 128, ST = 4, DEPTH = 2;
 constexpr float EPS = 1e-6f;
 constexpr size_t MiB = 1u << 20;
 constexpr size_t WS_SGUW = 1 * MiB;
-constexpr size_t WS_W = 2 * MiB, W_LAYER = 22 * MiB, W_IN = 0, W_OUT = 4 * MiB, W_UP = 6 * MiB, W_DN = 14 * MiB;
-constexpr size_t WS_XN = 46 * MiB, WS_O = 79 * MiB, WS_H = 112 * MiB, WS_Z = 112 * MiB, WS_CAT = 182 * MiB, WS_X = 244 * MiB  , WS_END = 246 * MiB;
-constexpr int CW_SEAM = 4096, SEAM_BANK = 4096;
+constexpr size_t WS_W = 2 * MiB, W_LAYER = 24 * MiB, W_IN = 0, W_OUT = 9 * MiB / 2, W_UP = 7 * MiB, W_DN = 31 * MiB / 2;
+constexpr size_t WS_XN = 50 * MiB, WS_O = 84 * MiB, WS_H = 120 * MiB, WS_Z = 120 * MiB, WS_CAT = 189 * MiB, WS_END = 255 * MiB;
+static_assert(WS_Z + (size_t)16896 * ZP * 2 <= WS_CAT && WS_XN + (size_t)16896 * DP * 2 <= WS_O && WS_CAT + (size_t)16896 * DP * 2 <= WS_H + (size_t)16896 * FP * 2 && WS_H + (size_t)16896 * FP * 2 <= WS_END, "d_ws map");
 constexpr int LDS_BYTES = 147456;
 constexpr int MISC_OFF = LDS_BYTES - 256;
 constexpr size_t WS_CTL = 0, CTL_ZERO_BYTES = 128 * 1024;
@@ -248,7 +264,7 @@
 #pragma unroll
     for (int j = 0; j < 4; ++j) { const int n = (lane >> 3) + 8 * j; const LAS float* s = scr + (8 * c) * 33 + n;
         v4u o; o.x = pg8::cvt_pk_bf16(s[0 * 33], s[1 * 33]); o.y = pg8::cvt_pk_bf16(s[2 * 33], s[3 * 33]); o.z = pg8::cvt_pk_bf16(s[4 * 33], s[5 * 33]); o.w = pg8::cvt_pk_bf16(s[6 * 33], s[7 * 33]);
-        *(v4u*)(d.WT + (size_t)(d.n0 + n) * d.K + d.k0 + 8 * c) = o; }
+        *(v4u*)(d.WT + (size_t)(d.n0 + n) * (d.K + WPAD) + d.k0 + 8 * c) = o; }
     LDS_WAIT();
 }
 __device__ __forceinline__ void fold_item(const float* __restrict__ W, bf16* __restrict__ WT, const float* __restrict__ wp, const float* __restrict__ ps, LAS float* scr, int item, int lane) {
@@ -267,7 +283,7 @@
 #pragma unroll
     for (int j = 0; j < 4; ++j) { const int nn = (lane >> 3) + 8 * j; const LAS float* s = scr2 + (8 * c) * 33 + nn;
         v4u o; o.x = pk2(s[0 * 33], s[1 * 33]); o.y = pk2(s[2 * 33], s[3 * 33]); o.z = pk2(s[4 * 33], s[5 * 33]); o.w = pk2(s[6 * 33], s[7 * 33]);
-        *(v4u*)(WT + (size_t)(n0 + nn) * K + k0 + 8 * c) = o; }
+        *(v4u*)(WT + (size_t)(n0 + nn) * (K + WPAD) + k0 + 8 * c) = o; }
     LDS_WAIT();
 }
 __device__ __forceinline__ void rms_row_to_bf16(const float* __restrict__ xrow, bf16* __restrict__ orow, int lane) {
@@ -281,21 +297,31 @@
     for (int j = 0; j < 4; ++j) { v2u o; o.x = pk2(v[j].x * rstd, v[j].y * rstd); o.y = pk2(v[j].z * rstd, v[j].w * rstd); o8[64 * j] = o; }
 }
 struct EwRow { f32x4 x[4]; v2u o[4]; };
-__device__ __forceinline__ void ew_load(EwRow& r, const float* __restrict__ xrow, const bf16* __restrict__ orow, int lane) {
-    const f32x4* xr = (const f32x4*)xrow + lane; const v2u* orr = (const v2u*)orow + lane;
-#pragma unroll
-    for (int j = 0; j < 4; ++j) { r.x[j] = xr[64 * j]; r.o[j] = orr[64 * j]; }
-}
-__device__ __forceinline__ void ew_finish(EwRow& r, const f32x4 (&gg)[4], float* __restrict__ Xrow, bf16* __restrict__ xnrow, bool write_xn, int lane) {
+__device__ __forceinline__ f32x4 unpack4(const v2u w) { return (f32x4){__uint_as_float(w.x << 16), __uint_as_float(w.x & 0xffff0000u), __uint_as_float(w.y << 16), __uint_as_float(w.y & 0xffff0000u)}; }
+__device__ __forceinline__ void ew_load(EwRow& r, const float* __restrict__ xrow32, const bf16* __restrict__ xrow16, bool src16, const bf16* __restrict__ orow, int lane) {
+    const v2u* orr = (const v2u*)orow + lane;
+    if (src16) { const v2u* xr = (const v2u*)xrow16 + lane;
+#pragma unroll
+        for (int j = 0; j < 4; ++j) r.x[j] = unpack4(xr[64 * j]); }
+    else { const f32x4* xr = (const f32x4*)xrow32 + lane;
+#pragma unroll
+        for (int j = 0; j < 4; ++j) r.x[j] = xr[64 * j]; }
+#pragma unroll
+    for (int j = 0; j < 4; ++j) r.o[j] = orr[64 * j];
+}
+__device__ __forceinline__ void ew_finish(EwRow& r, const f32x4 (&gg)[4], float* __restrict__ Xrow32, bf16* __restrict__ Xrow16, bool dst16, bf16* __restrict__ xnrow, bool write_xn, int lane) {
     f32x4 o[4]; float so = 0.f;
 #pragma unroll
-    for (int j = 0; j < 4; ++j) { const v2u w = r.o[j];
-        o[j].x = __uint_as_float(w.x << 16); o[j].y = __uint_as_float(w.x & 0xffff0000u); o[j].z = __uint_as_float(w.y << 16); o[j].w = __uint_as_float(w.y & 0xffff0000u);
-        so += (o[j].x * o[j].x + o[j].y * o[j].y) + (o[j].z * o[j].z + o[j].w * o[j].w); }
+    for (int j = 0; j < 4; ++j) { o[j] = unpack4(r.o[j]); so += (o[j].x * o[j].x + o[j].y * o[j].y) + (o[j].z * o[j].z + o[j].w * o[j].w); }
     const float rs = rsqrtf(wave_sum(so) * (1.f / DM) + EPS); float s1 = 0.f;
-    f32x4* Xr = (f32x4*)Xrow + lane;
-#pragma unroll
-    for (int j = 0; j < 4; ++j) { f32x4 x = r.x[j] + o[j] * rs * gg[j]; r.x[j] = x; s1 += (x.x * x.x + x.y * x.y) + (x.z * x.z + x.w * x.w); Xr[64 * j] = x; }
+#pragma unroll
+    for (int j = 0; j < 4; ++j) { f32x4 x = r.x[j] + o[j] * rs * gg[j]; r.x[j] = x; s1 += (x.x * x.x + x.y * x.y) + (x.z * x.z + x.w * x.w); }
+    if (dst16) { v2u* Xr = (v2u*)Xrow16 + lane;
+#pragma unroll
+        for (int j = 0; j < 4; ++j) { v2u w; w.x = pg8::cvt_pk_bf16(r.x[j].x, r.x[j].y); w.y = pg8::cvt_pk_bf16(r.x[j].z, r.x[j].w); Xr[64 * j] = w; } }
+    else { f32x4* Xr = (f32x4*)Xrow32 + lane;
+#pragma unroll
+        for (int j = 0; j < 4; ++j) Xr[64 * j] = r.x[j]; }
     if (write_xn) { const float r1 = rsqrtf(wave_sum(s1) * (1.f / DM) + EPS); v2u* o8 = (v2u*)xnrow + lane;
 #pragma unroll
         for (int j = 0; j < 4; ++j) { v2u w; w.x = pg8::cvt_pk_bf16(r.x[j].x * r1, r.x[j].y * r1); w.y = pg8::cvt_pk_bf16(r.x[j].z * r1, r.x[j].w * r1); o8[64 * j] = w; } }
@@ -315,7 +341,7 @@
     for (int t = t0; t < t0 + nrows; ++t) {
         const float a = POOL_A(t); S += a;
         const float cnt = SAMPLE ? (float)w : (float)(t + 1 < w ? t + 1 : w);
-        CAT[(rowbase + t) * DM + c] = (bf16)f2bf(S / cnt - a);
+        CAT[(rowbase + t) * DP + c] = (bf16)f2bf(S / cnt - a);
         const int e = t - w + 1; S -= POOL_A(e);
     }
     const int T = SAMPLE ? ST : SEQ;
@@ -337,7 +363,7 @@
 #pragma unroll 4
     for (int t = t0; t < t0 + nrows; ++t) {
         const float e0 = SH_E(t); const float bg = bf2f(zc[(size_t)t * ZP + 1280]);
-        CAT[(rowbase + t) * DM + 768 + c] = (bf16)f2bf(bg * (w0 * e2 + w1 * e1 + w2 * e0));
+        CAT[(rowbase + t) * DP + 768 + c] = (bf16)f2bf(bg * (w0 * e2 + w1 * e1 + w2 * e0));
         e2 = e1; e1 = e0;
     }
     const int T = SAMPLE ? ST : SEQ;
@@ -351,7 +377,7 @@
     const int c = h * 64 + lane;
     const size_t rowbase = SAMPLE ? (size_t)MP + (size_t)seq * ST : (size_t)seq * SEQ;
     const bf16* zc = Z + rowbase * ZP + c;
-    bf16* oc = CAT + rowbase * DM + 256 + c;
+    bf16* oc = CAT + rowbase * DP + 256 + c;
     const int T = SAMPLE ? ST : SEQ;
     const bool last = (t0 + nrows == T);
     const int nin = nrows + 30;
@@ -378,7 +404,7 @@
             const float mean = wave_sum(cv) * (1.f / 64.f); const float d = cv - mean;
             const float var = wave_sum(d * d) * (1.f / 64.f);
             const float y = d * rsqrtf(var + EPS) * gg + bb;
-            oc[(unsigned)(t0 + tq + q) * DM] = (bf16)f2bf(y * sigm(y)); }
+            oc[(unsigned)(t0 + tq + q) * DP] = (bf16)f2bf(y * sigm(y)); }
     }
     LDS_WAIT();
 }
@@ -397,14 +423,14 @@
     for (int j = 0; j < W - 1; ++j) { float f[8]; unpack8(raw[j], f);
 #pragma unroll
         for (int i = 0; i < 8; ++i) S[i] += f[i]; }
-    bf16* ob = CAT + (rowbase + tb) * DM + c0;
+    bf16* ob = CAT + (rowbase + tb) * DP + c0;
     const bool lastseg = (t0 + 64 == SEQ);
 #pragma unroll
     for (int j = 0; j < 8; ++j) { float a[8], o[8], od[8]; unpack8(raw[j + W - 1], a); unpack8(raw[j], od);
         const int t = tb + j; const float inv = 1.f / (float)(t + 1 < W ? t + 1 : W);
 #pragma unroll
         for (int i = 0; i < 8; ++i) { S[i] += a[i]; o[i] = S[i] * inv - a[i]; S[i] -= od[i]; }
-        *(v4u*)(ob + j * DM) = pack8(o);
+        *(v4u*)(ob + j * DP) = pack8(o);
         if (lastseg && t >= SEQ - 15) { float* np = newp + ((size_t)seq * 15 + (t - (SEQ - 15))) * GW + c0; *(f32x4*)np = (f32x4){a[0], a[1], a[2], a[3]}; *(f32x4*)(np + 4) = (f32x4){a[4], a[5], a[6], a[7]}; }
     }
 }
@@ -427,12 +453,12 @@
       unpack8(Cv[1], c); unpack8(Hv[1], hh);
 #pragma unroll
       for (int i = 0; i < 8; ++i) e1[i] = c[i] * hh[i]; }
-    bf16* ob = CAT + (rowbase + tb) * DM + 768 + c0;
+    bf16* ob = CAT + (rowbase + tb) * DP + 768 + c0;
 #pragma unroll
     for (int j = 0; j < 8; ++j) { float c[8], hh[8], b[8], o[8]; unpack8(Cv[j + 2], c); unpack8(Hv[j + 2], hh); unpack8(Bv[j], b);
 #pragma unroll
         for (int i = 0; i < 8; ++i) { const float e0 = c[i] * hh[i]; o[i] = b[i] * (w0[i] * e2[i] + w1[i] * e1[i] + w2[i] * e0); e2[i] = e1[i]; e1[i] = e0; }
-        *(v4u*)(ob + j * DM) = pack8(o); }
+        *(v4u*)(ob + j * DP) = pack8(o); }
     if (t0 + 64 == SEQ && rr == 7) { float* np = news + (size_t)seq * 2 * GW + c0;
         *(f32x4*)np = (f32x4){e2[0], e2[1], e2[2], e2[3]}; *(f32x4*)(np + 4) = (f32x4){e2[4], e2[5], e2[6], e2[7]};
         *(f32x4*)(np + GW) = (f32x4){e1[0], e1[1], e1[2], e1[3]}; *(f32x4*)(np + GW + 4) = (f32x4){e1[4], e1[5], e1[6], e1[7]}; }
@@ -476,7 +502,7 @@
     float gg[8], bb[8];
 #pragma unroll
     for (int i = 0; i < 8; ++i) { gg[i] = lg[c0 + i]; bb[i] = lb[c0 + i]; }
-    bf16* ob = CAT + (rowbase + t0) * DM + 256 + c0;
+    bf16* ob = CAT + (rowbase + t0) * DP + 256 + c0;
 #pragma unroll
     for (int j = 0; j < 4; ++j) { const int r = 8 * j + rr; const f32x4 a = *(const LAS f32x4*)(gL + r * 64 + cg * 8), b = *(const LAS f32x4*)(gL + r * 64 + cg * 8 + 4);
         float x[8] = {a[0], a[1], a[2], a[3], b[0], b[1], b[2], b[3]};
@@ -487,7 +513,7 @@
         const float rstd = rsqrtf(sum8(q) * (1.f / 64.f) + EPS);
 #pragma unroll
         for (int i = 0; i < 8; ++i) { const float yy = x[i] * rstd * gg[i] + bb[i]; x[i] = yy * sigm(yy); }
-        *(v4u*)(ob + r * DM) = pack8(x); }
+        *(v4u*)(ob + r * DP) = pack8(x); }
     LDS_WAIT();
 }
 __device__ __forceinline__ int sgu_swz(int c, int chunk) { return (chunk ^ ((c & 15) ^ (c >> 4))) << 3; }
@@ -540,7 +566,7 @@
 #pragma unroll
         for (int nt = 0; nt < 4; ++nt) { const float u0 = __uint_as_float(uv[nt].x << 16), u1 = __uint_as_float(uv[nt].x & 0xffff0000u), u2 = __uint_as_float(uv[nt].y << 16), u3 = __uint_as_float(uv[nt].y & 0xffff0000u);
             v2u w; w.x = pg8::cvt_pk_bf16(u0 * (acc[nt][0] + bt), u1 * (acc[nt][1] + bt)); w.y = pg8::cvt_pk_bf16(u2 * (acc[nt][2] + bt), u3 * (acc[nt][3] + bt));
-            *(v2u*)(CAT + (r0 + t) * DM + 512 + h * 64 + nt * 16 + 4 * fq) = w; }
+            *(v2u*)(CAT + (r0 + t) * DP + 512 + h * 64 + nt * 16 + 4 * fq) = w; }
     }
     LDS_WAIT();
 }
@@ -557,7 +583,7 @@
 #pragma unroll
         for (int s = 0; s <= t; ++s) sv += Wf[((size_t)h * 128 + t) * 128 + s] * vn[s];
         const float u = bf2f(Z[(rowbase + t) * ZP + 768 + c]);
-        CAT[(rowbase + t) * DM + 512 + c] = (bf16)f2bf(u * sv); }
+        CAT[(rowbase + t) * DP + 512 + c] = (bf16)f2bf(u * sv); }
 }
 
 #define XB_TMO      128
@@ -629,25 +655,24 @@
 }
 
 template <int NT, int ACT, int K>
-__device__ __forceinline__ void small_gemm_tile(LAS unsigned char* lds, const bf16* __restrict__ A, const bf16* __restrict__ Bt, bf16* __restrict__ O, int ldc, int m0, int n0, int tid) {
+__device__ __forceinline__ void small_gemm_tile(LAS unsigned char* lds, const bf16* __restrict__ A, const bf16* __restrict__ Bt, bf16* __restrict__ O, int ldc, int lda, int ldb, int m0, int n0, int tid) {
     constexpr int NC = 16 * NT, KW = K / 8, NCH = KW / 128;
     const int wave = __builtin_amdgcn_readfirstlane(tid >> 6), lane = tid & 63, fr = lane & 15, fq = lane >> 4;
-    const bf16* ap = A + (size_t)(m0 + fr) * K + wave * KW + fq * 8;
-    const bf16* bp = Bt + (size_t)(n0 + fr) * K + wave * KW + fq * 8;
+    const bf16* ap = A + (size_t)(m0 + fr) * lda + wave * KW + fq * 8;
+    const bf16* bp = Bt + (size_t)(n0 + fr) * ldb + wave * KW + fq * 8;
     f32x4 acc[4][NT];
 #pragma unroll
     for (int m = 0; m < 4; ++m)
 #pragma unroll
         for (int n = 0; n < NT; ++n) acc[m][n] = (f32x4){0.f, 0.f, 0.f, 0.f};
-    bf16x8 fa[4][4], fb[4][NT];
-#pragma unroll
-    for (int c = 0; c < NCH; ++c) {
+    if constexpr (NCH == 1) {
+        bf16x8 fa[4][4], fb[4][NT];
 #pragma unroll
         for (int s_ = 0; s_ < 4; ++s_) {
 #pragma unroll
-            for (int m = 0; m < 4; ++m) fa[s_][m] = *(const bf16x8*)(ap + (size_t)m * 16 * K + c * 128 + s_ * 32);
-#pragma unroll
-            for (int n = 0; n < NT; ++n) fb[s_][n] = *(const bf16x8*)(bp + (size_t)n * 16 * K + c * 128 + s_ * 32); }
+            for (int m = 0; m < 4; ++m) fa[s_][m] = *(const bf16x8*)(ap + (size_t)m * 16 * lda + s_ * 32);
+#pragma unroll
+            for (int n = 0; n < NT; ++n) fb[s_][n] = *(const bf16x8*)(bp + (size_t)n * 16 * ldb + s_ * 32); }
         __builtin_amdgcn_sched_barrier(0);
 #pragma unroll
         for (int s_ = 0; s_ < 4; ++s_)
@@ -656,6 +681,27 @@
 #pragma unroll
                 for (int n = 0; n < NT; ++n) acc[m][n] = __builtin_amdgcn_mfma_f32_16x16x32_bf16(fa[s_][m], fb[s_][n], acc[m][n], 0, 0, 0);
         __builtin_amdgcn_sched_barrier(0);
+    } else {
+        constexpr int NC2 = KW / 64;
+        bf16x8 fa[3][2][4], fb[3][2][NT];
+#define SG_LD(buf, c) do { _Pragma("unroll") for (int s_ = 0; s_ < 2; ++s_) { \
+            _Pragma("unroll") for (int m = 0; m < 4; ++m) fa[buf][s_][m] = *(const bf16x8*)(ap + (size_t)m * 16 * lda + (c) * 64 + s_ * 32); \
+            _Pragma("unroll") for (int n = 0; n < NT; ++n) fb[buf][s_][n] = *(const bf16x8*)(bp + (size_t)n * 16 * ldb + (c) * 64 + s_ * 32); } } while (0)
+        SG_LD(0, 0); SG_LD(1, 1);
+        __builtin_amdgcn_sched_barrier(0);
+#pragma unroll
+        for (int c = 0; c < NC2; ++c) {
+            if (c + 2 < NC2) SG_LD((c + 2) % 3, c + 2);
+            __builtin_amdgcn_sched_barrier(0);
+#pragma unroll
+            for (int s_ = 0; s_ < 2; ++s_)
+#pragma unroll
+                for (int m = 0; m < 4; ++m)
+#pragma unroll
+                    for (int n = 0; n < NT; ++n) acc[m][n] = __builtin_amdgcn_mfma_f32_16x16x32_bf16(fa[c % 3][s_][m], fb[c % 3][s_][n], acc[m][n], 0, 0, 0);
+            __builtin_amdgcn_sched_barrier(0);
+        }
+#undef SG_LD
     }
     LAS float* P = (LAS float*)lds + wave * (64 * NC);
 #pragma unroll
@@ -743,7 +789,7 @@
               }
             }
 #undef TR_DECODE
-            for (int m = gw; m < MT; m += NGW) rms_row_to_bf16(m < MP ? args.in[0] + (size_t)m * DM : args.in[1] + (size_t)(m - MP) * DM, XN + (size_t)m * DM, lane);
+            for (int m = gw; m < MT; m += NGW) rms_row_to_bf16(m < MP ? args.in[0] + (size_t)m * DM : args.in[1] + (size_t)(m - MP) * DM, XN + (size_t)m * DP, lane);
             for (int e = bx * (NWAVES * 64) + tid; e < DEPTH * 4 * 128 * 128; e += G * NWAVES * 64) { const int t = (e >> 7) & 127, s = e & 127; SGW[e] = (bf16)(s <= t ? f2bf(args.in[19][e]) : 0u); }
         } else {
             const int l = (ph - 1) / 7, k = (ph - 1) - 7 * l;
@@ -753,16 +799,16 @@
                 const bf16* Bt = (const bf16*)(wl + (k == 0 ? W_IN : k == 2 ? W_OUT : W_DN));
                 bf16* O = (bf16*)(ws + (k == 0 ? WS_Z : WS_O));
                 const int N = k == 0 ? INW : DM, K = k == 5 ? FF : DM;
-                pg8::Gemm g{A, Bt, MP, N, K}; pg8::StaticOrder S; S.init(MP, N, G, bx);
-                pg8::EpiBf16<0> E{O, k == 0 ? ZP : N};
+                pg8::Gemm g{A, Bt, MP, N, K, k == 5 ? FP : DP, K + WPAD}; pg8::StaticOrder S; S.init(MP, N, G, bx);
+                pg8::EpiBf16<0> E{O, k == 0 ? ZP : OP};
                 pg8::gemm_phase<pg8::EpiBf16<0>, pg8::StaticOrder, true, true>(lds, g, S, E, tid);
-                if (k == 0) { for (int j = bx; j < (MS / 64) * (INW / 64); j += G) small_gemm_tile<4, 0, DM>(lds, A, Bt, O, ZP, MP + ((j >> 5) & 7) * 64, SMALL_TN(j, INW / 64) * 64, tid); }
-                else { for (int j = bx; j < (MS / 64) * (DM / 32); j += G) { if (k == 2) small_gemm_tile<2, 0, DM>(lds, A, Bt, O, N, MP + ((j >> 5) & 7) * 64, SMALL_TN(j, DM / 32) * 32, tid); else small_gemm_tile<2, 0, FF>(lds, A, Bt, O, N, MP + ((j >> 5) & 7) * 64, SMALL_TN(j, DM / 32) * 32, tid); } }
+                if (k == 0) { for (int j = bx; j < (MS / 64) * (INW / 64); j += G) small_gemm_tile<4, 0, DM>(lds, A, Bt, O, ZP, DP, DM + WPAD, MP + ((j >> 5) & 7) * 64, SMALL_TN(j, INW / 64) * 64, tid); }
+                else { for (int j = bx; j < (MS / 64) * (DM / 32); j += G) { if (k == 2) small_gemm_tile<2, 0, DM>(lds, A, Bt, O, OP, DP, DM + WPAD, MP + ((j >> 5) & 7) * 64, SMALL_TN(j, DM / 32) * 32, tid); else small_gemm_tile<2, 0, FF>(lds, A, Bt, O, OP, FP, FF + WPAD, MP + ((j >> 5) & 7) * 64, SMALL_TN(j, DM / 32) * 32, tid); } }
             } else if (k == 4) {
-                pg8::Gemm g{(const bf16*)(ws + WS_XN), (const bf16*)(wl + W_UP), MP, FF, DM}; pg8::StaticOrder S; S.init(MP, FF, G, bx);
-                pg8::EpiBf16<1> E{(bf16*)(ws + WS_H), FF};
+                pg8::Gemm g{(const bf16*)(ws + WS_XN), (const bf16*)(wl + W_UP), MP, FF, DM, DP, DM + WPAD}; pg8::StaticOrder S; S.init(MP, FF, G, bx);
+                pg8::EpiBf16<1> E{(bf16*)(ws + WS_H), FP};
                 pg8::gemm_phase<pg8::EpiBf16<1>, pg8::StaticOrder, true, true>(lds, g, S, E, tid);
-                for (int j = bx; j < (MS / 64) * (FF / 64); j += G) small_gemm_tile<4, 1, DM>(lds, (const bf16*)(ws + WS_XN), (const bf16*)(wl + W_UP), (bf16*)(ws + WS_H), FF, MP + ((j >> 5) & 7) * 64, SMALL_TN(j, FF / 64) * 64, tid);
+                for (int j = bx; j < (MS / 64) * (FF / 64); j += G) small_gemm_tile<4, 1, DM>(lds, (const bf16*)(ws + WS_XN), (const bf16*)(wl + W_UP), (bf16*)(ws + WS_H), FP, DP, DM + WPAD, MP + ((j >> 5) & 7) * 64, SMALL_TN(j, FF / 64) * 64, tid);
             } else if (k == 1) {
                 const int vcu = (G % 8 == 0) ? (bx % 8) * (G / 8) + bx / 8 : bx; const int gw = vcu * NWAVES + wave, NGW = G * NWAVES;
                 LAS float* scr = (LAS float*)(lds + wave * WAVE_SCR);
@@ -804,18 +850,20 @@
                 f32x4 gg[4];
 #pragma unroll
                 for (int j = 0; j < 4; ++j) gg[j] = ((const f32x4*)g + lane)[64 * j];
-#define EW_XSRC(m) (from_input ? ((m) < MP ? args.in[0] + (size_t)(m) * DM : args.in[1] + (size_t)((m) - MP) * DM) : X + (size_t)(m) * DM)
                 const int m_lo = 0;
+#define EW_X32(m) ((m) < MP ? args.in[0] + (size_t)(m) * DM : args.in[1] + (size_t)((m) - MP) * DM)
+                bf16* X16 = (bf16*)args.out;
+                const bool dst16 = write_xn;
 #pragma unroll 1
                 for (int m = m_lo + gw; m < MT; m += 2 * NGW) {
                     const int m2 = m + NGW; const bool two = m2 < MT;
                     EwRow ra, rb;
-                    ew_load(ra, EW_XSRC(m), OB + (size_t)m * DM, lane);
-                    { const int mc = two ? m2 : m; ew_load(rb, EW_XSRC(mc), OB + (size_t)mc * DM, lane); }
-                    ew_finish(ra, gg, X + (size_t)m * DM, XN + (size_t)m * DM, write_xn, lane);
-                    if (two) ew_finish(rb, gg, X + (size_t)m2 * DM, XN + (size_t)m2 * DM, write_xn, lane);
+                    ew_load(ra, EW_X32(m), X16 + (size_t)m * 2 * DM, !from_input, OB + (size_t)m * OP, lane);
+                    { const int mc = two ? m2 : m; ew_load(rb, EW_X32(mc), X16 + (size_t)mc * 2 * DM, !from_input, OB + (size_t)mc * OP, lane); }
+                    ew_finish(ra, gg, X + (size_t)m * DM, X16 + (size_t)m * 2 * DM, dst16, XN + (size_t)m * DP, write_xn, lane);
+                    if (two) ew_finish(rb, gg, X + (size_t)m2 * DM, X16 + (size_t)m2 * 2 * DM, dst16, XN + (size_t)m2 * DP, write_xn, lane);
                 }
-#undef EW_XSRC
+#undef EW_X32
             }
         }
         ++ph;
```

Measured after the change: 1.094 ms. -2.1%, faster.
